# Kernel optimization log

Measured on AMD Instinct MI355X. Metric: run time of the kernel, lower is better.

## Reference

```python
"""Hybrid decoder block with parallel head groups (Hymba-style integration).

One pre-norm layer: a single combined input projection feeds two token mixers
side by side, (A) a short gated depthwise-convolution mixer (LFM2 / Hymba style)
and (B) native sparse attention (NSA: compressed-block, gathered top-k selected-block
and sliding-window branches, each with its own K/V, merged by sigmoid gates) using
ALiBi distance penalties. Each mixer output is RMS-normalised per head group,
concatenated and sent through one output projection, then a SwiGLU FFN, then a
final RMSNorm.

Inputs:  x (BATCH, SEQ, D_MODEL) float32 plus per-layer parameters stacked on a
leading DEPTH axis. Output: (BATCH, SEQ, D_MODEL).
"""
import jax, jax.numpy as jnp
from jax import lax
import numpy as np

D_MODEL = 1024
BATCH = 2
SEQ = 8192
DEPTH = 1

CONV_CH = D_MODEL // 2
CONV_K = 3
N_HEADS = 8
HEAD_DIM = (D_MODEL // 2) // N_HEADS
N_KV_HEADS = 2
GQA = N_HEADS // N_KV_HEADS
N_BRANCH = 3
CMP_BLOCK = 32
CMP_STRIDE = 16
CMP_HIDDEN = 256
SEL_BLOCK = 64
SEL_TOP = 16
WINDOW = 512
Q_BLOCK = 128
D_FF = ((8 * D_MODEL // 3 + 255) // 256) * 256
NORM_EPS = 1e-6


def _proj_sizes():
    kv = N_KV_HEADS * HEAD_DIM
    return [CONV_CH, CONV_CH, CONV_CH, N_HEADS * HEAD_DIM, kv, kv, kv, kv, kv, kv, N_HEADS * N_BRANCH]


def _split_points():
    return [int(v) for v in np.cumsum(_proj_sizes())[:-1]]


def _rmsnorm(x, g):
    xf = x.astype(jnp.float32)
    y = xf * lax.rsqrt(jnp.mean(xf * xf, axis=-1, keepdims=True) + NORM_EPS)
    return (y * g.astype(jnp.float32)).astype(x.dtype)


def _masked_softmax(s, mask):
    s = jnp.where(mask, s, -jnp.inf)
    m = jnp.max(s, axis=-1, keepdims=True)
    m = jnp.where(jnp.isfinite(m), m, 0.0)
    e = jnp.where(mask, jnp.exp(s - m), 0.0)
    return e / jnp.maximum(jnp.sum(e, axis=-1, keepdims=True), 1e-30)


def _alibi_slopes():
    h = jnp.arange(1, N_HEADS + 1, dtype=jnp.float32)
    return jnp.exp2(-8.0 * h / N_HEADS)


def _short_conv(b_gate, c_gate, h, conv_w):
    u = c_gate * h
    up = jnp.pad(u, ((0, 0), (CONV_K - 1, 0), (0, 0)))
    S = u.shape[1]
    conv = sum(conv_w[i] * up[:, i:i + S] for i in range(CONV_K))
    return b_gate * conv


def _compress(k, pos, w1, w2):
    B, S = k.shape[:2]
    nc = (S - CMP_BLOCK) // CMP_STRIDE + 1
    idx = CMP_STRIDE * jnp.arange(nc)[:, None] + jnp.arange(CMP_BLOCK)[None, :]
    blk = k[:, idx] + pos[None, None, :, None, :]
    blk = blk.transpose(0, 1, 3, 2, 4).reshape(B, nc, N_KV_HEADS, CMP_BLOCK * HEAD_DIM)
    return jax.nn.gelu(blk @ w1) @ w2


def _nsa(q, k_cmp, v_cmp, k_sel, v_sel, k_win, v_win, gates,
         k_cmp_pos, k_cmp_w1, k_cmp_w2, v_cmp_pos, v_cmp_w1, v_cmp_w2):
    B, S = q.shape[:2]
    f32 = jnp.float32
    scale = HEAD_DIM ** -0.5
    slopes = _alibi_slopes().reshape(N_KV_HEADS, GQA)[None, :, :, None, None]

    kc = _compress(k_cmp, k_cmp_pos, k_cmp_w1, k_cmp_w2)
    vc = _compress(v_cmp, v_cmp_pos, v_cmp_w1, v_cmp_w2)
    nc = kc.shape[1]
    c_start = CMP_STRIDE * jnp.arange(nc)
    c_end = c_start + CMP_BLOCK - 1

    n_sel = S // SEL_BLOCK
    n_top = min(SEL_TOP, n_sel)
    s_start = SEL_BLOCK * jnp.arange(n_sel)
    ov = jnp.minimum(c_end[:, None] + 1, s_start[None, :] + SEL_BLOCK) - jnp.maximum(c_start[:, None], s_start[None, :])
    overlap = jnp.clip(ov, 0).astype(f32) / CMP_BLOCK
    ks_blk = k_sel.reshape(B, n_sel, SEL_BLOCK, N_KV_HEADS, HEAD_DIM).transpose(0, 3, 1, 2, 4)
    vs_blk = v_sel.reshape(B, n_sel, SEL_BLOCK, N_KV_HEADS, HEAD_DIM).transpose(0, 3, 1, 2, 4)
    bi = jnp.arange(B)[:, None, None, None]
    ki = jnp.arange(N_KV_HEADS)[None, :, None, None]

    kw_pad = jnp.pad(k_win, ((0, 0), (WINDOW, 0), (0, 0), (0, 0)))
    vw_pad = jnp.pad(v_win, ((0, 0), (WINDOW, 0), (0, 0), (0, 0)))

    nq = S // Q_BLOCK
    qb = q.reshape(B, nq, Q_BLOCK, N_KV_HEADS, GQA, HEAD_DIM).transpose(1, 0, 2, 3, 4, 5)
    gb = gates.reshape(B, nq, Q_BLOCK, N_KV_HEADS, GQA, N_BRANCH).transpose(1, 0, 2, 3, 4, 5)
    starts = jnp.arange(nq, dtype=jnp.int32) * Q_BLOCK

    def block(args):
        qi, gi, q0 = args
        t = q0 + jnp.arange(Q_BLOCK, dtype=jnp.int32)

        dist_c = (t[:, None] - c_end[None, :]).astype(f32)
        s_c = jnp.einsum('bqkgd,bnkd->bkgqn', qi, kc).astype(f32) * scale - slopes * dist_c
        p_c = _masked_softmax(s_c, dist_c >= 0)
        o_c = jnp.einsum('bkgqn,bnkd->bqkgd', p_c.astype(vc.dtype), vc)

        imp = jnp.einsum('bkgqn,nj->bkqj', p_c, overlap)
        jblk = jnp.arange(n_sel)[None, :]
        imp = jnp.where(s_start[None, :] > t[:, None], -jnp.inf, imp)
        forced = (jblk == 0) | (jblk == (t[:, None] // SEL_BLOCK))
        imp = jnp.where(forced, jnp.inf, imp)
        _, idx = lax.top_k(imp, n_top)
        k_g = ks_blk[bi, ki, idx].reshape(B, N_KV_HEADS, Q_BLOCK, n_top * SEL_BLOCK, HEAD_DIM)
        v_g = vs_blk[bi, ki, idx].reshape(B, N_KV_HEADS, Q_BLOCK, n_top * SEL_BLOCK, HEAD_DIM)
        pos = (idx[..., None] * SEL_BLOCK + jnp.arange(SEL_BLOCK)).reshape(B, N_KV_HEADS, Q_BLOCK, n_top * SEL_BLOCK)
        dist_s = (t[None, None, :, None] - pos).astype(f32)[:, :, None]
        s_s = jnp.einsum('bqkgd,bkqmd->bkgqm', qi, k_g).astype(f32) * scale - slopes * dist_s
        p_s = _masked_softmax(s_s, dist_s >= 0)
        o_s = jnp.einsum('bkgqm,bkqmd->bqkgd', p_s.astype(v_g.dtype), v_g)

        kwi = lax.dynamic_slice_in_dim(kw_pad, q0, Q_BLOCK + WINDOW, axis=1)
        vwi = lax.dynamic_slice_in_dim(vw_pad, q0, Q_BLOCK + WINDOW, axis=1)
        kpos = q0 - WINDOW + jnp.arange(Q_BLOCK + WINDOW, dtype=jnp.int32)
        dist_w = t[:, None] - kpos[None, :]
        mask_w = (dist_w >= 0) & (dist_w < WINDOW) & (kpos[None, :] >= 0)
        s_w = jnp.einsum('bqkgd,bskd->bkgqs', qi, kwi).astype(f32) * scale - slopes * dist_w.astype(f32)
        p_w = _masked_softmax(s_w, mask_w)
        o_w = jnp.einsum('bkgqs,bskd->bqkgd', p_w.astype(vwi.dtype), vwi)

        return gi[..., 0:1] * o_c + gi[..., 1:2] * o_s + gi[..., 2:3] * o_w

    out = lax.map(block, (qb, gb, starts))
    return out.transpose(1, 0, 2, 3, 4, 5).reshape(B, S, N_HEADS * HEAD_DIM)


def setup_inputs(seed: int = 0) -> dict:
    key = jax.random.key(seed)
    ks = jax.random.split(key, 20)
    nrm = jax.random.normal
    d_in = sum(_proj_sizes())
    f = jnp.float32
    return {
        "x": nrm(ks[0], (BATCH, SEQ, D_MODEL), f),
        "norm1_g": 1.0 + 0.1 * nrm(ks[1], (DEPTH, D_MODEL), f),
        "w_in": nrm(ks[2], (DEPTH, D_MODEL, d_in), f) * D_MODEL ** -0.5,
        "conv_w": nrm(ks[3], (DEPTH, CONV_K, CONV_CH), f) * CONV_K ** -0.5,
        "k_cmp_pos": 0.1 * nrm(ks[4], (DEPTH, CMP_BLOCK, HEAD_DIM), f),
        "k_cmp_w1": nrm(ks[5], (DEPTH, CMP_BLOCK * HEAD_DIM, CMP_HIDDEN), f) * (CMP_BLOCK * HEAD_DIM) ** -0.5,
        "k_cmp_w2": nrm(ks[6], (DEPTH, CMP_HIDDEN, HEAD_DIM), f) * CMP_HIDDEN ** -0.5,
        "v_cmp_pos": 0.1 * nrm(ks[7], (DEPTH, CMP_BLOCK, HEAD_DIM), f),
        "v_cmp_w1": nrm(ks[8], (DEPTH, CMP_BLOCK * HEAD_DIM, CMP_HIDDEN), f) * (CMP_BLOCK * HEAD_DIM) ** -0.5,
        "v_cmp_w2": nrm(ks[9], (DEPTH, CMP_HIDDEN, HEAD_DIM), f) * CMP_HIDDEN ** -0.5,
        "gn_conv_g": 1.0 + 0.1 * nrm(ks[10], (DEPTH, CONV_CH), f),
        "gn_nsa_g": 1.0 + 0.1 * nrm(ks[11], (DEPTH, N_HEADS * HEAD_DIM), f),
        "w_out": nrm(ks[12], (DEPTH, CONV_CH + N_HEADS * HEAD_DIM, D_MODEL), f) * (CONV_CH + N_HEADS * HEAD_DIM) ** -0.5,
        "norm2_g": 1.0 + 0.1 * nrm(ks[13], (DEPTH, D_MODEL), f),
        "w_gate": nrm(ks[14], (DEPTH, D_MODEL, D_FF), f) * D_MODEL ** -0.5,
        "w_up": nrm(ks[15], (DEPTH, D_MODEL, D_FF), f) * D_MODEL ** -0.5,
        "w_down": nrm(ks[16], (DEPTH, D_FF, D_MODEL), f) * D_FF ** -0.5,
        "norm_f_g": 1.0 + 0.1 * nrm(ks[17], (D_MODEL,), f),
    }


def reference(x, norm1_g, w_in, conv_w, k_cmp_pos, k_cmp_w1, k_cmp_w2, v_cmp_pos, v_cmp_w1, v_cmp_w2,
              gn_conv_g, gn_nsa_g, w_out, norm2_g, w_gate, w_up, w_down, norm_f_g):
    h = x
    B, S, _ = x.shape
    for l in range(DEPTH):
        u = _rmsnorm(h, norm1_g[l])
        proj = u @ w_in[l]
        cb, cc, ch, q, kc, vc, ksl, vsl, kw, vw, g = jnp.split(proj, _split_points(), axis=-1)

        conv_out = _short_conv(cb, cc, ch, conv_w[l])

        kvs = lambda t_: t_.reshape(B, S, N_KV_HEADS, HEAD_DIM)
        qh = q.reshape(B, S, N_KV_HEADS, GQA, HEAD_DIM)
        gates = jax.nn.sigmoid(g.reshape(B, S, N_KV_HEADS, GQA, N_BRANCH))
        nsa_out = _nsa(qh, kvs(kc), kvs(vc), kvs(ksl), kvs(vsl), kvs(kw), kvs(vw), gates,
                       k_cmp_pos[l], k_cmp_w1[l], k_cmp_w2[l], v_cmp_pos[l], v_cmp_w1[l], v_cmp_w2[l])

        mixed = jnp.concatenate([_rmsnorm(conv_out, gn_conv_g[l]), _rmsnorm(nsa_out, gn_nsa_g[l])], axis=-1)
        h = h + mixed @ w_out[l]

        u2 = _rmsnorm(h, norm2_g[l])
        h = h + (jax.nn.silu(u2 @ w_gate[l]) * (u2 @ w_up[l])) @ w_down[l]
    return _rmsnorm(h, norm_f_g)
```

## Files before the change

kernel.hip:

```cpp
#include <hip/hip_runtime.h>
#include <cstdio>
#include <cstdint>
#include <cmath>
#define MK_SLOW_NSA 0
#define MK_SLOW_CMP 0
#define MK_FUSED 1
namespace pg8 {
#define PG8_LAS __attribute__((address_space(3)))
typedef unsigned short bf16_t;
typedef short bf16x8 __attribute__((ext_vector_type(8)));
typedef float f32x4 __attribute__((ext_vector_type(4)));
typedef unsigned u32x4 __attribute__((ext_vector_type(4)));
constexpr int BM = 256, BK = 64, HALF = 128, HTB = HALF * BK * 2  , STAGE_BYTES = 8 * HTB, NXCD = 8, WGM = 8;

__host__ __device__ __forceinline__ int lds_byte(int r, int c) { const int st = (r >> 4) * 2 + (c >> 5), rr = r & 15, cc = c & 31, ob = rr * 64 + cc * 2; return st * 1024 + (ob ^ (((ob >> 9) & 1) << 5)); }
__host__ __device__ __forceinline__ void stage_rc(int b, int& R, int& C) { const int st = b / 1024, sb = b % 1024, swz = sb ^ (((sb >> 9) & 1) << 5); R = (st >> 1) * 16 + swz / 64; C = (st & 1) * 32 + (swz % 64) / 2; }
__host__ __device__ __forceinline__ int perm32(int rho) { const int n = rho >> 4, i = rho & 15; return 8 * (i >> 2) + 4 * n + (i & 3); }

struct Unit { int pm, pn; };
struct Gemm { const bf16_t* A; const bf16_t* Bt; int M, N, K; };

struct StaticOrder {
    int nM, nN, nwg, G, c;
    __host__ __device__ void init(int M, int N, int G_, int c_) { nM = M / BM; nN = N / BM; nwg = nM * nN; G = G_; c = c_; }
    __host__ __device__ bool next(int i, Unit& u) const {
        const long L = (long)i * G + c; if (L >= nwg) return false;
        int wgid = (int)L; { const int q = nwg / NXCD, r = nwg % NXCD, xcd = wgid % NXCD, off = wgid / NXCD; wgid = (xcd < r ? xcd * (q + 1) : r * (q + 1) + (xcd - r) * q) + off; }
        const int nig = WGM * nN, gid = wgid / nig, fm = gid * WGM, gsz = (nM - fm) < WGM ? (nM - fm) : WGM;
        u.pm = fm + ((wgid % nig) % gsz); u.pn = (wgid % nig) / gsz; return true;
    }
    __device__ __forceinline__ void a_ready(const Unit&) const {}
    __device__ __forceinline__ void done(const Unit&) const {}
};

__device__ __forceinline__ unsigned cvt_pk_bf16(float lo, float hi) { unsigned r; asm volatile("v_cvt_pk_bf16_f32 %0, %1, %2" : "=v"(r) : "v"(lo), "v"(hi)); return r; }
typedef float f32x2 __attribute__((ext_vector_type(2)));
__device__ __forceinline__ f32x2 gelu_pk(f32x2 v) {
    const f32x2 av = __builtin_elementwise_abs(v), d = av * 0.2316418882f + 1.0f;
    f32x2 t; t.x = __builtin_amdgcn_rcpf(d.x); t.y = __builtin_amdgcn_rcpf(d.y);
    f32x2 q = t * 0.5307027145f + (-0.7265760135f); q = q * t + 0.7107068705f; q = q * t + (-0.142248368f); q = q * t + 0.127414796f; q = q * t;
    const f32x2 s = (v * v) * (-0.72134752044f);
    f32x2 e; e.x = __builtin_amdgcn_exp2f(s.x); e.y = __builtin_amdgcn_exp2f(s.y);
    const f32x2 m = v * (q * e), r = v - m;
    f32x2 o; o.x = v.x < 0.f ? m.x : r.x; o.y = v.y < 0.f ? m.y : r.y; return o;
}

template <int ACT  > struct EpiBf16 {
    static constexpr bool PERM = true, AFTER_DRAIN = false; static_assert(ACT == 0 || ACT == 1, "EpiBf16: ACT is 0 (none) or 1 (gelu_pk)");
    bf16_t* O; int ldc; const float* bias; int split_cols; size_t split_stride; float scale0;
    __device__ __forceinline__ void operator()(const f32x4 (&acc)[2][2][4][2], const Unit& u, int wr, int wc, int fr, int fq) const {
        const int row0 = u.pm * BM + wr * 64 + fr; int colt = u.pn * BM; bf16_t* base = O;
        float sc = 1.f; if (split_cols) { const int t = colt / split_cols; base += (size_t)t * split_stride; colt -= t * split_cols; if (t == 0) sc = scale0; }
        const int col0 = colt + wc * 32 + 8 * fq, bcol0 = u.pn * BM + wc * 32 + 8 * fq;
        f32x4 bv[2][2];
#pragma unroll
        for (int bj = 0; bj < 2; ++bj)
#pragma unroll
            for (int n = 0; n < 2; ++n) bv[bj][n] = bias ? *(const f32x4*)(bias + bcol0 + bj * HALF + 4 * n) : (f32x4){0.f, 0.f, 0.f, 0.f};
#pragma unroll
        for (int ai = 0; ai < 2; ++ai)
#pragma unroll
            for (int m = 0; m < 4; ++m) { bf16_t* rowp = base + (size_t)(row0 + ai * HALF + m * 16) * ldc + col0;
#pragma unroll
                for (int bj = 0; bj < 2; ++bj) { f32x4 v0 = acc[ai][bj][m][0] + bv[bj][0], v1 = acc[ai][bj][m][1] + bv[bj][1];
                    if (ACT == 1) { f32x2 a = gelu_pk((f32x2){v0[0], v0[1]}), b = gelu_pk((f32x2){v0[2], v0[3]}), c = gelu_pk((f32x2){v1[0], v1[1]}), d = gelu_pk((f32x2){v1[2], v1[3]});
                        v0 = (f32x4){a.x, a.y, b.x, b.y}; v1 = (f32x4){c.x, c.y, d.x, d.y}; }
                    v0 = v0 * sc; v1 = v1 * sc; u32x4 w; w.x = cvt_pk_bf16(v0[0], v0[1]); w.y = cvt_pk_bf16(v0[2], v0[3]); w.z = cvt_pk_bf16(v1[0], v1[1]); w.w = cvt_pk_bf16(v1[2], v1[3]);
                    *(u32x4*)(rowp + bj * HALF) = w; } }
    }
};

template <class Epi, class Sched, bool ALIGN_EPI = false, bool SP2 = false, bool SWAP = false>
__device__ __forceinline__ void gemm_phase(PG8_LAS unsigned char* lds, const Gemm g, const Sched& S, const Epi& E) {
    const int tid = threadIdx.x, wid = __builtin_amdgcn_readfirstlane(tid >> 6), lane = tid & 63, wr = wid >> 2, wc = wid & 3, fr = lane & 15, fq = lane >> 4;
    const int K = g.K, nt = K / BK;
    unsigned voffA[2], voffB[2];
#pragma unroll
    for (int i = 0; i < 2; ++i) { int R, C; stage_rc(tid * 16 + i * 8192, R, C); const int Rb = Epi::PERM ? ((R & ~31) + perm32(R & 31)) : R;
        voffA[i] = (unsigned)(R * K + C) * 2u; voffB[i] = (unsigned)(Rb * K + C) * 2u; }
    const size_t kstep = (size_t)(BK * 2);
    const size_t hstep = (size_t)HALF * K * 2;
    const size_t tstep = 2 * hstep;
    const unsigned ldsw = (unsigned)wid * 1024u;
    const int aoff = lds_byte(wr * 64 + fr, fq * 8), boff = lds_byte(wc * 32 + fr, fq * 8);
#define PG8_SA(b, h) (((b) * 2 + (h)) * HTB)
#define PG8_SB(b, h) ((4 + (b) * 2 + (h)) * HTB)
#define PG8_STAGE(bufoff, gbase, voff) do { _Pragma("unroll") for (int _i = 0; _i < 2; ++_i) \
        __builtin_amdgcn_global_load_lds((const unsigned*)((const char*)(gbase) + (voff)[_i]), (PG8_LAS unsigned*)(lds + (bufoff) + ldsw + _i * 8192), 16, 0, 0); } while (0)
#define PG8_LDA(dst, b, h) do { _Pragma("unroll") for (int m = 0; m < 4; ++m) _Pragma("unroll") for (int k = 0; k < 2; ++k) dst[m][k] = *(const PG8_LAS bf16x8*)(lds + PG8_SA(b, h) + aoff + m * 2048 + k * 1024); } while (0)
#define PG8_LDB(dst, b, h) do { _Pragma("unroll") for (int n = 0; n < 2; ++n) _Pragma("unroll") for (int k = 0; k < 2; ++k) dst[n][k] = *(const PG8_LAS bf16x8*)(lds + PG8_SB(b, h) + boff + n * 2048 + k * 1024); } while (0)
#define PG8_MMA(ai, bj, At, Bt) do { __builtin_amdgcn_s_setprio(1); _Pragma("unroll") for (int m = 0; m < 4; ++m) _Pragma("unroll") for (int n = 0; n < 2; ++n) _Pragma("unroll") for (int k = 0; k < 2; ++k) \
        acc[ai][bj][m][n] = SWAP ? __builtin_amdgcn_mfma_f32_16x16x32_bf16(At[m][k], Bt[n][k], acc[ai][bj][m][n], 0, 0, 0) : __builtin_amdgcn_mfma_f32_16x16x32_bf16(Bt[n][k], At[m][k], acc[ai][bj][m][n], 0, 0, 0); __builtin_amdgcn_s_setprio(0); } while (0)
#define PG8_WAIT_V(n) asm volatile("s_waitcnt vmcnt(" #n ")" ::: "memory")
#define PG8_WAIT_L(n) asm volatile("s_waitcnt lgkmcnt(" #n ")" ::: "memory")
#define PG8_BAR __builtin_amdgcn_s_barrier()
#define PG8_SCHED __builtin_amdgcn_sched_barrier(0)
    Unit cur, nxt; int ui = 0;
    if (!S.next(0, cur)) return;
    f32x4 acc[2][2][4][2];
#pragma unroll
    for (int a = 0; a < 2; ++a)
#pragma unroll
        for (int b = 0; b < 2; ++b)
#pragma unroll
            for (int m = 0; m < 4; ++m)
#pragma unroll
                for (int n = 0; n < 2; ++n) acc[a][b][m][n] = (f32x4){0.f, 0.f, 0.f, 0.f};
    bf16x8 At[4][2], B0[2][2], B1[2][2];
    const char* cA = (const char*)g.A + (size_t)cur.pm * tstep; const char* cB = (const char*)g.Bt + (size_t)cur.pn * tstep;
    S.a_ready(cur);
    if constexpr (SP2) {
        PG8_STAGE(PG8_SB(0, 0), cB, voffB); PG8_STAGE(PG8_SB(0, 1), cB + hstep, voffB); PG8_STAGE(PG8_SA(0, 0), cA, voffA); PG8_STAGE(PG8_SA(0, 1), cA + hstep, voffA);
        if (wr == 1) PG8_BAR;
        PG8_WAIT_V(2); PG8_BAR;
        PG8_STAGE(PG8_SB(1, 0), cB + kstep, voffB); PG8_STAGE(PG8_SA(1, 0), cA + kstep, voffA); PG8_STAGE(PG8_SB(1, 1), cB + hstep + kstep, voffB);
        PG8_WAIT_V(6); PG8_BAR;
    } else {
        PG8_STAGE(PG8_SB(0, 0), cB, voffB); PG8_STAGE(PG8_SA(0, 0), cA, voffA); PG8_STAGE(PG8_SB(0, 1), cB + hstep, voffB); PG8_STAGE(PG8_SA(0, 1), cA + hstep, voffA);
        if (wr == 1) PG8_BAR;
        PG8_WAIT_V(4); PG8_BAR;
        PG8_STAGE(PG8_SB(1, 0), cB + kstep, voffB); PG8_STAGE(PG8_SA(1, 0), cA + kstep, voffA); PG8_STAGE(PG8_SB(1, 1), cB + hstep + kstep, voffB);
        PG8_WAIT_V(6); PG8_BAR;
    }
    for (;;) {
        const bool has_next = S.next(ui + 1, nxt);
        const char* nA = has_next ? (const char*)g.A + (size_t)nxt.pm * tstep : cA; const char* nB = has_next ? (const char*)g.Bt + (size_t)nxt.pn * tstep : cB;
        for (int t = 0; t < nt; t += 2) {
            const bool last = (t == nt - 2);
            const char* a1 = cA + (size_t)(t + 1) * kstep;
            const char* a2 = last ? nA : cA + (size_t)(t + 2) * kstep; const char* b2 = last ? nB : cB + (size_t)(t + 2) * kstep;
            const char* a3 = a2 + kstep; const char* b3 = b2 + kstep;
            if (last && has_next) S.a_ready(nxt);
            if constexpr (SP2) {
            PG8_LDB(B0, 0, 0); PG8_LDB(B1, 0, 1); PG8_SCHED; PG8_LDA(At, 0, 0); PG8_STAGE(PG8_SA(1, 1), a1 + hstep, voffA);
            PG8_WAIT_V(8); PG8_WAIT_L(0); PG8_BAR; PG8_MMA(0, 0, At, B0); PG8_MMA(0, 1, At, B1); PG8_BAR; PG8_SCHED;
            PG8_LDA(At, 0, 1); PG8_STAGE(PG8_SB(0, 0), b2, voffB); PG8_STAGE(PG8_SB(0, 1), b2 + hstep, voffB); PG8_STAGE(PG8_SA(0, 0), a2, voffA);
            PG8_WAIT_V(8); PG8_WAIT_L(0); PG8_BAR; PG8_MMA(1, 0, At, B0); PG8_MMA(1, 1, At, B1); PG8_BAR; PG8_SCHED;
            PG8_LDB(B0, 1, 0); PG8_LDB(B1, 1, 1); PG8_SCHED; PG8_LDA(At, 1, 0); PG8_STAGE(PG8_SA(0, 1), a2 + hstep, voffA);
            PG8_WAIT_V(8); PG8_WAIT_L(0); PG8_BAR; PG8_MMA(0, 0, At, B0); PG8_MMA(0, 1, At, B1); PG8_BAR; PG8_SCHED;
            PG8_LDA(At, 1, 1); PG8_STAGE(PG8_SB(1, 0), b3, voffB); PG8_STAGE(PG8_SB(1, 1), b3 + hstep, voffB); PG8_STAGE(PG8_SA(1, 0), a3, voffA);
            PG8_WAIT_V(8); PG8_WAIT_L(0); PG8_BAR; PG8_MMA(1, 0, At, B0); PG8_MMA(1, 1, At, B1); PG8_BAR; PG8_SCHED;
            } else {
            PG8_LDB(B0, 0, 0); PG8_SCHED; PG8_LDA(At, 0, 0); PG8_STAGE(PG8_SA(1, 1), a1 + hstep, voffA);
            PG8_WAIT_L(8); PG8_BAR; PG8_WAIT_L(0); PG8_MMA(0, 0, At, B0); PG8_BAR; PG8_SCHED;
            PG8_LDB(B1, 0, 1); PG8_STAGE(PG8_SB(0, 0), b2, voffB);
            PG8_BAR; PG8_WAIT_L(0); PG8_MMA(0, 1, At, B1); PG8_BAR;
            PG8_LDA(At, 0, 1); PG8_STAGE(PG8_SA(0, 0), a2, voffA);
            PG8_BAR; PG8_WAIT_L(0); PG8_MMA(1, 0, At, B0); PG8_BAR; PG8_SCHED;
            PG8_STAGE(PG8_SB(0, 1), b2 + hstep, voffB);
            PG8_WAIT_V(6); PG8_BAR; PG8_MMA(1, 1, At, B1); PG8_BAR;
            PG8_LDB(B0, 1, 0); PG8_SCHED; PG8_LDA(At, 1, 0); PG8_STAGE(PG8_SA(0, 1), a2 + hstep, voffA);
            PG8_WAIT_L(8); PG8_BAR; PG8_WAIT_L(0); PG8_MMA(0, 0, At, B0); PG8_BAR; PG8_SCHED;
            PG8_LDB(B1, 1, 1); PG8_STAGE(PG8_SB(1, 0), b3, voffB);
            PG8_BAR; PG8_WAIT_L(0); PG8_MMA(0, 1, At, B1); PG8_BAR;
            PG8_LDA(At, 1, 1); PG8_STAGE(PG8_SA(1, 0), a3, voffA);
            PG8_BAR; PG8_WAIT_L(0); PG8_MMA(1, 0, At, B0); PG8_BAR; PG8_SCHED;
            PG8_STAGE(PG8_SB(1, 1), b3 + hstep, voffB);
            PG8_WAIT_V(6); PG8_BAR; PG8_MMA(1, 1, At, B1); PG8_BAR;
            }
        }
        if constexpr (ALIGN_EPI) { if (wr == 0) PG8_BAR; }
        if constexpr (!Epi::AFTER_DRAIN) { E(acc, cur, wr, wc, fr, fq); S.done(cur); }
        if (!has_next) break;
#pragma unroll
        for (int a = 0; a < 2; ++a)
#pragma unroll
            for (int b = 0; b < 2; ++b)
#pragma unroll
                for (int m = 0; m < 4; ++m)
#pragma unroll
                    for (int n = 0; n < 2; ++n) acc[a][b][m][n] = (f32x4){0.f, 0.f, 0.f, 0.f};
        cur = nxt; cA = nA; cB = nB; ++ui;
        if constexpr (ALIGN_EPI) { if (wr == 1) PG8_BAR; }
    }
    PG8_WAIT_V(0);
    if constexpr (!ALIGN_EPI) { if (wr == 0) PG8_BAR; }
    PG8_BAR;
    if constexpr (Epi::AFTER_DRAIN) { E.fused(acc, cur, wr, wc, fr, fq, lds, wid, lane); S.done(cur); }
#undef PG8_SA
#undef PG8_SB
#undef PG8_STAGE
#undef PG8_LDA
#undef PG8_LDB
#undef PG8_MMA
#undef PG8_WAIT_V
#undef PG8_WAIT_L
#undef PG8_BAR
#undef PG8_SCHED
}
}
#ifndef PG8_SP2
#define PG8_SP2 true
#endif

constexpr int NWAVES = 8;
constexpr int BATCH = 2, SEQ = 8192, M = BATCH * SEQ, DM = 1024, DIN = 2840, NPROJ = 3072, CC = 512, NH = 8, HD = 64, NKV = 2, GQ = 4;
constexpr int NCMP = 511, NCP = 512, NSEL = 128, NTOP = 16, WIN = 512, DFF = 2816, CMPH = 256, CMPK = 2048;
constexpr int SC_CB = 0, SC_CC = 512, SC_CH = 1024, SC_Q = 1536, SC_KC = 2048, SC_VC = 2176, SC_KS = 2304, SC_VS = 2432, SC_KW = 2560, SC_VW = 2688, SC_G = 2816;
constexpr float EPS = 1e-6f;
constexpr float LOG2E = 1.4426950408889634f;
constexpr float C2 = 0.125f * LOG2E;

constexpr size_t MiB = 1u << 20;
constexpr size_t WS_CTL = 0, CTL_ZERO_BYTES = 1 * MiB;
constexpr size_t WS_SSQ1 = 1 * MiB, WS_SSQ2 = 2 * MiB;
constexpr size_t WS_GATE = 3 * MiB;
constexpr size_t WS_KCMP = 5 * MiB, WS_VCMPT = 5 * MiB + 512 * 1024;
constexpr size_t WS_WIN = 6 * MiB, WS_WOUT = 12 * MiB, WS_WGU = 14 * MiB, WS_WDN = 25 * MiB;
constexpr size_t WS_CW1K = 30 * MiB + 512 * 1024, WS_CW1V = 31 * MiB + 512 * 1024, WS_CW2K = 32 * MiB + 512 * 1024, WS_CW2V = WS_CW2K + 32 * 1024;
constexpr size_t WS_C1P = WS_CW2K + 64 * 1024;
constexpr size_t WS_XN = 34 * MiB;
constexpr size_t WS_CB = 66 * MiB, WS_U = 82 * MiB, WS_Q = 98 * MiB, WS_KCVC = 114 * MiB, WS_KSKW = 122 * MiB, WS_VST = 130 * MiB, WS_VWT = 134 * MiB;
constexpr size_t WS_MIXED = 138 * MiB;
constexpr size_t WS_ACT = 66 * MiB;
constexpr size_t WS_NSAOUT = 170 * MiB, WS_ACMP = 202 * MiB, WS_HID = 220 * MiB, WS_COUT = 223 * MiB;
constexpr size_t WS_END = 256 * MiB;
constexpr int CW_TMO = 0, CW_CODE = 1, CW_BAR = 4096;

constexpr int RING_OFF = 0, RING_BYTES = 131072;
constexpr int LDSCTL_OFF = RING_BYTES, MISC_OFF = LDSCTL_OFF + 320;
constexpr int LDS_BYTES = 147456;

#define GAS __attribute__((address_space(1)))
#define LAS __attribute__((address_space(3)))
typedef unsigned short bf16;
typedef unsigned v4u __attribute__((ext_vector_type(4)));
typedef unsigned v2u __attribute__((ext_vector_type(2)));
typedef float f32x4 __attribute__((ext_vector_type(4)));
typedef short bf16x8 __attribute__((ext_vector_type(8)));
typedef GAS unsigned gu32;
#define RLX_AGENT __ATOMIC_RELAXED, __HIP_MEMORY_SCOPE_AGENT
#define LDS_WAIT() asm volatile("s_waitcnt lgkmcnt(0)" ::: "memory")
#define VM_WAIT() asm volatile("s_waitcnt vmcnt(0)" ::: "memory")
__device__ __forceinline__ unsigned f2bf(float f) { unsigned u = __builtin_bit_cast(unsigned, f); return (u + 0x7fffu + ((u >> 16) & 1u)) >> 16; }
__device__ __forceinline__ unsigned pk2(float lo, float hi) { return f2bf(lo) | (f2bf(hi) << 16); }
__device__ __forceinline__ float bf2f(unsigned b) { return __uint_as_float(b << 16); }
__device__ __forceinline__ float bflo(unsigned w) { return __uint_as_float(w << 16); }
__device__ __forceinline__ float bfhi(unsigned w) { return __uint_as_float(w & 0xffff0000u); }

#define XB_TMO      128
#define XB_XCNT(j)  (256  + 64 * (j))
#define XB_XSUB(j)  (1280 + 64 * (j))
#define XB_XGEN(j)  (2304 + 64 * (j))
#define XB_TOP      3328
#define XB_TOPGEN   3392
#define XCD_BAR_WORDS 3456
#define XB_SPIN_CAP (1u << 18)
__device__ __forceinline__ unsigned xb_ld(unsigned* p)              { return __hip_atomic_load(p, __ATOMIC_RELAXED, __HIP_MEMORY_SCOPE_AGENT); }
__device__ __forceinline__ unsigned xb_add(unsigned* p, unsigned v) { return __hip_atomic_fetch_add(p, v, __ATOMIC_RELAXED, __HIP_MEMORY_SCOPE_AGENT); }
__device__ __forceinline__ unsigned xb_xcc_id() { return (unsigned)__builtin_amdgcn_s_getreg((3 << 11) | 20) & 0xFu; }
#define XB_SPIN(cond, bar) do { unsigned _sp = 0; while (cond) { __builtin_amdgcn_s_sleep(1); \
    if ((++_sp & 255u) == 0u) { if (xb_ld(&(bar)[XB_TMO])) break; if (_sp > XB_SPIN_CAP) { atomicAdd(&(bar)[XB_TMO], 1u); break; } } } } while (0)
struct XcdBarrier { unsigned* bar; unsigned x; volatile LAS unsigned* st; };
__device__ __forceinline__ XcdBarrier xcd_barrier_post(unsigned* bar, volatile LAS unsigned* st) {
    XcdBarrier b; b.bar = bar; b.x = xb_xcc_id(); b.st = st;
    if (threadIdx.x == 0) (void)xb_add(&bar[XB_XCNT(b.x)], 1u);
    return b;
}
__device__ __forceinline__ void xcd_barrier_complete(unsigned* bar, unsigned x, unsigned& nloc, unsigned& nx) {
    const unsigned G = gridDim.x * gridDim.y * gridDim.z;
    unsigned sum, cnt, mine, sp = 0u;
    for (;;) {
        sum = 0u; cnt = 0u; mine = 0u;
#pragma unroll
        for (unsigned j = 0; j < 16; ++j) { const unsigned c = xb_ld(&bar[XB_XCNT(j)]); sum += c; cnt += (c > 0u) ? 1u : 0u; mine = (j == x) ? c : mine; }
        if (sum == G) break;
        __builtin_amdgcn_s_sleep(1);
        if ((++sp & 255u) == 0u) { if (xb_ld(&bar[XB_TMO])) break; if (sp > XB_SPIN_CAP) { atomicAdd(&bar[XB_TMO], 1u); break; } }
    }
    nloc = mine > 0u ? mine : 1u; nx = cnt > 0u ? cnt : 1u;
}
__device__ __forceinline__ void xcd_barrier(const XcdBarrier& b) {
    asm volatile("s_waitcnt vmcnt(0)" ::: "memory");
    __syncthreads();
    if (threadIdx.x == 0) {
        unsigned* bar = b.bar;
        __builtin_amdgcn_s_waitcnt(0);
        unsigned nloc = b.st[0], nx = b.st[1];
        if (nloc == 0u) { xcd_barrier_complete(bar, b.x, nloc, nx); b.st[0] = nloc; b.st[1] = nx; }
        const unsigned old = xb_add(&bar[XB_XSUB(b.x)], 1u);
        const unsigned gen = old / nloc;
        if (old + 1u == (gen + 1u) * nloc) {
            __builtin_amdgcn_fence(__ATOMIC_RELEASE, "agent");
            asm volatile("s_waitcnt vmcnt(0)" ::: "memory");
            const unsigned og = xb_add(&bar[XB_TOP], 1u);
            const unsigned tg = og / nx;
            if (og + 1u == (tg + 1u) * nx) xb_add(&bar[XB_TOPGEN], 1u);
            else XB_SPIN(xb_ld(&bar[XB_TOPGEN]) == tg, bar);
            __builtin_amdgcn_fence(__ATOMIC_ACQUIRE, "agent");
            xb_add(&bar[XB_XGEN(b.x)], 1u);
            asm volatile("s_waitcnt vmcnt(0)" ::: "memory");
        } else {
            XB_SPIN(xb_ld(&bar[XB_XGEN(b.x)]) == gen, bar);
            __builtin_amdgcn_fence(__ATOMIC_ACQUIRE, "agent");
            asm volatile("s_waitcnt vmcnt(0)" ::: "memory");
        }
    }
    __syncthreads();
}

struct Frame {
    LAS unsigned char* lds;
    volatile LAS unsigned* MISC;
    gu32* ctl;
    int tid, lane, wave;
    int vcu, G;
    const float* in[18];
    float* out; unsigned char* ws;
};
__device__ __forceinline__ float wave_sum(float v) {
#pragma unroll
    for (int o = 1; o < 64; o <<= 1) v += __shfl_xor(v, o);
    return v;
}

namespace pg8 {
struct EpiInProj {
    static constexpr bool PERM = true, AFTER_DRAIN = false;
    bf16_t *CB, *U, *Q, *KCVC, *KSKW; float* GATE;
    __device__ __forceinline__ void operator()(const f32x4 (&acc)[2][2][4][2], const Unit& u, int wr, int wc, int fr, int fq) const {
        const int row0 = u.pm * BM + wr * 64 + fr; const int pn = u.pn;
        if (pn >= 2 && pn <= 5) {
#pragma unroll
            for (int ai = 0; ai < 2; ++ai)
#pragma unroll
                for (int m = 0; m < 4; ++m) { bf16_t* rowp = U + (size_t)(row0 + ai * HALF + m * 16) * 512 + (pn - 2) * 128 + wc * 32 + 8 * fq;
                    const f32x4 v0 = acc[ai][0][m][0] * acc[ai][1][m][0], v1 = acc[ai][0][m][1] * acc[ai][1][m][1];
                    u32x4 w; w.x = cvt_pk_bf16(v0[0], v0[1]); w.y = cvt_pk_bf16(v0[2], v0[3]); w.z = cvt_pk_bf16(v1[0], v1[1]); w.w = cvt_pk_bf16(v1[2], v1[3]);
                    *(u32x4*)rowp = w; }
        } else if (pn == 11) {
            if (wc == 0 && fq < 3) {
#pragma unroll
                for (int ai = 0; ai < 2; ++ai)
#pragma unroll
                    for (int m = 0; m < 4; ++m) { float* gp = GATE + (size_t)(row0 + ai * HALF + m * 16) * 32 + 8 * fq;
#pragma unroll
                        for (int n = 0; n < 2; ++n) { const f32x4 v = acc[ai][0][m][n]; f32x4 o;
#pragma unroll
                            for (int i = 0; i < 4; ++i) o[i] = __builtin_amdgcn_rcpf(1.0f + __builtin_amdgcn_exp2f(-v[i] * 1.4426950408889634f));
                            *(f32x4*)(gp + 4 * n) = o; } }
            }
        } else {
            bf16_t* base; int ld, coff; float sc = 1.f;
            if (pn < 2) { base = CB; ld = 512; coff = pn * 256; }
            else if (pn < 8) { base = Q; ld = 512; coff = (pn - 6) * 256; sc = 0.125f * 1.4426950408889634f; }
            else if (pn == 8) { base = KCVC; ld = 256; coff = 0; }
            else { base = KSKW; ld = 256; coff = 0; }
#pragma unroll
            for (int ai = 0; ai < 2; ++ai)
#pragma unroll
                for (int m = 0; m < 4; ++m) { bf16_t* rowp = base + (size_t)(row0 + ai * HALF + m * 16) * ld + coff + wc * 32 + 8 * fq;
#pragma unroll
                    for (int bj = 0; bj < 2; ++bj) { const f32x4 v0 = acc[ai][bj][m][0] * sc, v1 = acc[ai][bj][m][1] * sc;
                        u32x4 w; w.x = cvt_pk_bf16(v0[0], v0[1]); w.y = cvt_pk_bf16(v0[2], v0[3]); w.z = cvt_pk_bf16(v1[0], v1[1]); w.w = cvt_pk_bf16(v1[2], v1[3]);
                        *(u32x4*)(rowp + bj * HALF) = w; } }
        }
    }
};
struct EpiVT {
    static constexpr bool PERM = false, AFTER_DRAIN = false;
    bf16_t *VST, *VWT;
    __device__ __forceinline__ void operator()(const f32x4 (&acc)[2][2][4][2], const Unit& u, int wr, int wc, int fr, int fq) const {
#pragma unroll
        for (int ai = 0; ai < 2; ++ai) {
            const int tok0 = u.pm * BM + ai * HALF + wr * 64; const int b = tok0 / 8192, blk = (tok0 % 8192) / 64;
#pragma unroll
            for (int bj = 0; bj < 2; ++bj)
#pragma unroll
                for (int n = 0; n < 2; ++n) { const int col = wc * 32 + n * 16 + fr, g = col >> 6, d = col & 63;
                    bf16_t* dp = (bj ? VWT : VST) + ((size_t)(((b * 2 + g) * 128 + blk) * 64 + d)) * 64 + 8 * (fq & 1) + 4 * (fq >> 1);
#pragma unroll
                    for (int m = 0; m < 4; ++m) { const f32x4 v = acc[ai][bj][m][n]; typedef unsigned u32x2 __attribute__((ext_vector_type(2)));
                        u32x2 w; w.x = cvt_pk_bf16(v[0], v[1]); w.y = cvt_pk_bf16(v[2], v[3]); *(u32x2*)(dp + 16 * m) = w; } }
        }
    }
};
struct EpiOutProj {
    static constexpr bool PERM = false, AFTER_DRAIN = false;
    const float* X; float* H; bf16_t* HBF; float* SSQ;
    __device__ __forceinline__ void operator()(const f32x4 (&acc)[2][2][4][2], const Unit& u, int wr, int wc, int fr, int fq) const {
        const int col0 = u.pn * BM + wc * 32 + 4 * fq;
#pragma unroll
        for (int ai = 0; ai < 2; ++ai)
#pragma unroll
            for (int m = 0; m < 4; ++m) { const int row = u.pm * BM + ai * HALF + wr * 64 + m * 16 + fr; const size_t off = (size_t)row * 1024 + col0; float s = 0.f;
#pragma unroll
                for (int bj = 0; bj < 2; ++bj)
#pragma unroll
                    for (int n = 0; n < 2; ++n) { const f32x4 h = *(const f32x4*)(X + off + bj * HALF + n * 16) + acc[ai][bj][m][n];
                        *(f32x4*)(H + off + bj * HALF + n * 16) = h; typedef unsigned u32x2 __attribute__((ext_vector_type(2)));
                        u32x2 w; w.x = cvt_pk_bf16(h[0], h[1]); w.y = cvt_pk_bf16(h[2], h[3]); *(u32x2*)(HBF + off + bj * HALF + n * 16) = w;
                        s += (h[0] * h[0] + h[1] * h[1]) + (h[2] * h[2] + h[3] * h[3]); }
                s += __shfl_xor(s, 16); s += __shfl_xor(s, 32);
                if (fq == 0) SSQ[(size_t)row * 16 + u.pn * 4 + wc] = s;
                asm volatile("" ::: "memory"); }
    }
};
struct EpiDown {
    static constexpr bool PERM = false, AFTER_DRAIN = false;
    float* H; float* SSQ;
    __device__ __forceinline__ void operator()(const f32x4 (&acc)[2][2][4][2], const Unit& u, int wr, int wc, int fr, int fq) const {
        const int col0 = u.pn * BM + wc * 32 + 4 * fq;
#pragma unroll
        for (int ai = 0; ai < 2; ++ai)
#pragma unroll
            for (int m = 0; m < 4; ++m) { const int row = u.pm * BM + ai * HALF + wr * 64 + m * 16 + fr; const size_t off = (size_t)row * 1024 + col0; float s = 0.f;
#pragma unroll
                for (int bj = 0; bj < 2; ++bj)
#pragma unroll
                    for (int n = 0; n < 2; ++n) { const f32x4 h = *(const f32x4*)(H + off + bj * HALF + n * 16) + acc[ai][bj][m][n];
                        *(f32x4*)(H + off + bj * HALF + n * 16) = h;
                        s += (h[0] * h[0] + h[1] * h[1]) + (h[2] * h[2] + h[3] * h[3]); }
                s += __shfl_xor(s, 16); s += __shfl_xor(s, 32);
                if (fq == 0) SSQ[(size_t)row * 16 + u.pn * 4 + wc] = s;
                asm volatile("" ::: "memory"); }
    }
};
struct EpiSwiGLU {
    static constexpr bool PERM = true, AFTER_DRAIN = false;
    const float* SSQ; bf16_t* ACT;
    __device__ __forceinline__ void operator()(const f32x4 (&acc)[2][2][4][2], const Unit& u, int wr, int wc, int fr, int fq) const {
        const int row0 = u.pm * BM + wr * 64 + fr;
#pragma unroll
        for (int ai = 0; ai < 2; ++ai)
#pragma unroll
            for (int m = 0; m < 4; ++m) { const int row = row0 + ai * HALF + m * 16; const f32x4* sp = (const f32x4*)(SSQ + (size_t)row * 16);
                const f32x4 a = sp[0], b = sp[1], c = sp[2], d = sp[3];
                const float ss = ((a[0] + a[1]) + (a[2] + a[3])) + ((b[0] + b[1]) + (b[2] + b[3])) + ((c[0] + c[1]) + (c[2] + c[3])) + ((d[0] + d[1]) + (d[2] + d[3]));
                const float rs = 1.0f / sqrtf(ss * (1.0f / 1024.0f) + 1e-6f);
                float o[8];
#pragma unroll
                for (int n = 0; n < 2; ++n)
#pragma unroll
                    for (int i = 0; i < 4; ++i) { const float g = acc[ai][0][m][n][i] * rs, up = acc[ai][1][m][n][i] * rs;
                        o[4 * n + i] = g * __builtin_amdgcn_rcpf(1.0f + __builtin_amdgcn_exp2f(-g * 1.4426950408889634f)) * up; }
                u32x4 w; w.x = cvt_pk_bf16(o[0], o[1]); w.y = cvt_pk_bf16(o[2], o[3]); w.z = cvt_pk_bf16(o[4], o[5]); w.w = cvt_pk_bf16(o[6], o[7]);
                *(u32x4*)(ACT + (size_t)row * 2816 + u.pn * 128 + wc * 32 + 8 * fq) = w;
                asm volatile("" ::: "memory"); }
    }
};
struct OrderInA { StaticOrder S;
    __device__ bool next(int i, Unit& u) const { const bool ok = S.next(i, u); if (ok && u.pn == 10) u.pn = 11; return ok; }
    __device__ __forceinline__ void a_ready(const Unit&) const {}
    __device__ __forceinline__ void done(const Unit&) const {} };
struct OrderInB { int G, c;
    __device__ bool next(int i, Unit& u) const { const int L = i * G + (c + G - (192 % G)) % G; if (L >= 64) return false; u.pm = L; u.pn = 10; return true; }
    __device__ __forceinline__ void a_ready(const Unit&) const {}
    __device__ __forceinline__ void done(const Unit&) const {} };
}

__device__ __forceinline__ void p0_item(const float* W, int N, int k0, int n0, int nvalid, const float* gk, bf16* WT, int ldw, int drow0, LAS float* scr, int lane) {
#pragma unroll 8
    for (int i = 0; i < 32; ++i) { const int kk = 2 * i + (lane >> 5), n = lane & 31;
        float v = (n < nvalid) ? W[(size_t)(k0 + kk) * N + n0 + n] : 0.f; if (gk) v *= gk[k0 + kk]; scr[kk * 33 + n] = v; }
    LDS_WAIT(); asm volatile("" ::: "memory");
    const int c = lane & 7;
#pragma unroll
    for (int j = 0; j < 4; ++j) { const int n = (lane >> 3) + 8 * j; const LAS float* s = scr + (8 * c) * 33 + n;
        v4u o; o.x = pk2(s[0 * 33], s[1 * 33]); o.y = pk2(s[2 * 33], s[3 * 33]); o.z = pk2(s[4 * 33], s[5 * 33]); o.w = pk2(s[6 * 33], s[7 * 33]);
        *(GAS v4u*)(WT + (size_t)(drow0 + n) * ldw + k0 + 8 * c) = o; }
    LDS_WAIT(); asm volatile("" ::: "memory");
}
__device__ __forceinline__ int win_dst_row(int n0) {
    if (n0 < SC_CC) return n0;
    if (n0 < SC_CH) { const int c = n0 - SC_CC; return 256 * (2 + (c >> 7)) + (c & 127); }
    if (n0 < SC_Q) { const int c = n0 - SC_CH; return 256 * (2 + (c >> 7)) + 128 + (c & 127); }
    if (n0 < SC_VS) return n0;
    if (n0 < SC_KW) return n0 + 128;
    if (n0 < SC_VW) return n0 - 128;
    return n0;
}
__device__ __forceinline__ void rms_row_to_bf16(const float* xrow, const float* g, bf16* orow, int lane) {
    const GAS f32x4* xr = (const GAS f32x4*)xrow + lane; const GAS f32x4* gr = (const GAS f32x4*)g + lane;
    f32x4 v[4]; float s = 0.f;
#pragma unroll
    for (int j = 0; j < 4; ++j) { v[j] = xr[64 * j]; s += (v[j].x * v[j].x + v[j].y * v[j].y) + (v[j].z * v[j].z + v[j].w * v[j].w); }
    const float r = 1.0f / sqrtf(wave_sum(s) * (1.0f / 1024.0f) + EPS);
    GAS unsigned long long* o8 = (GAS unsigned long long*)orow + lane;
#pragma unroll
    for (int j = 0; j < 4; ++j) { const f32x4 gv = gr[64 * j];
        o8[64 * j] = (unsigned long long)pk2(v[j].x * r * gv.x, v[j].y * r * gv.y) | ((unsigned long long)pk2(v[j].z * r * gv.z, v[j].w * r * gv.w) << 32); }
}
__device__ __forceinline__ void p0_prologue(Frame& F) {
    LAS float* scr = (LAS float*)(F.lds + RING_OFF + F.wave * 16384);
    const int gw = F.vcu * NWAVES + F.wave, NGW = F.G * NWAVES;
    bf16* WIN_T = (bf16*)(F.ws + WS_WIN); bf16* WOUT_T = (bf16*)(F.ws + WS_WOUT); bf16* WGU_T = (bf16*)(F.ws + WS_WGU); bf16* WDN_T = (bf16*)(F.ws + WS_WDN);
    constexpr int I_IN = 16 * 89, I_OUT = 16 * 32, I_G = 16 * 88, I_U = 16 * 88, I_DN = 44 * 32, I_C1 = 32 * 8, I_C2 = 4 * 2, I_Z = 448, I_P = 128;
    constexpr int NITEMS = I_IN + I_OUT + I_G + I_U + I_DN + 2 * I_C1 + 2 * I_C2 + I_Z + I_P;
    for (int it = gw; it < NITEMS; it += NGW) {
        int r = it;
        if (r < I_IN) { const int kb = r / 89, nb = r % 89, n0 = 32 * nb; p0_item(F.in[2], DIN, 64 * kb, n0, min(32, DIN - n0), nullptr, WIN_T, 1024, win_dst_row(n0), scr, F.lane); continue; } r -= I_IN;
        if (r < I_OUT) { const int kb = r / 32, nb = r % 32; p0_item(F.in[12], 1024, 64 * kb, 32 * nb, 32, nullptr, WOUT_T, 1024, 32 * nb, scr, F.lane); continue; } r -= I_OUT;
        if (r < I_G) { const int kb = r / 88, nb = r % 88, n0 = 32 * nb; p0_item(F.in[14], DFF, 64 * kb, n0, 32, F.in[13], WGU_T, 1024, 256 * (n0 >> 7) + (n0 & 127), scr, F.lane); continue; } r -= I_G;
        if (r < I_U) { const int kb = r / 88, nb = r % 88, n0 = 32 * nb; p0_item(F.in[15], DFF, 64 * kb, n0, 32, F.in[13], WGU_T, 1024, 256 * (n0 >> 7) + 128 + (n0 & 127), scr, F.lane); continue; } r -= I_U;
        if (r < I_DN) { const int kb = r / 32, nb = r % 32; p0_item(F.in[16], 1024, 64 * kb, 32 * nb, 32, nullptr, WDN_T, DFF, 32 * nb, scr, F.lane); continue; } r -= I_DN;
        if (r < I_C1) { const int kb = r / 8, nb = r % 8; p0_item(F.in[5], CMPH, 64 * kb, 32 * nb, 32, nullptr, (bf16*)(F.ws + WS_CW1K), CMPK, 32 * nb, scr, F.lane); continue; } r -= I_C1;
        if (r < I_C1) { const int kb = r / 8, nb = r % 8; p0_item(F.in[8], CMPH, 64 * kb, 32 * nb, 32, nullptr, (bf16*)(F.ws + WS_CW1V), CMPK, 32 * nb, scr, F.lane); continue; } r -= I_C1;
        if (r < I_C2) { const int kb = r / 2, nb = r % 2; p0_item(F.in[6], HD, 64 * kb, 32 * nb, 32, nullptr, (bf16*)(F.ws + WS_CW2K), CMPH, 32 * nb, scr, F.lane); continue; } r -= I_C2;
        if (r < I_C2) { const int kb = r / 2, nb = r % 2; p0_item(F.in[9], HD, 64 * kb, 32 * nb, 32, nullptr, (bf16*)(F.ws + WS_CW2V), CMPH, 32 * nb, scr, F.lane); continue; } r -= I_C2;
        if (r < I_Z) { GAS v4u* z = (GAS v4u*)(WIN_T + (size_t)2848 * 1024) + (size_t)r * 64 + F.lane; *z = (v4u){0u, 0u, 0u, 0u}; continue; } r -= I_Z;
        { const int kv = r >> 6, ch = (r >> 2) & 15, cg = r & 3, col = 64 * cg + F.lane; const float* pos = F.in[kv ? 7 : 4]; const float* w1 = F.in[kv ? 8 : 5]; float a = 0.f;
#pragma unroll 16
          for (int k = 128 * ch; k < 128 * ch + 128; ++k) a = fmaf(pos[k], w1[(size_t)k * CMPH + col], a);
          ((float*)(F.ws + WS_C1P))[(kv * 16 + ch) * 256 + col] = a; }
    }
    for (int m = gw; m < M; m += NGW) rms_row_to_bf16(F.in[0] + (size_t)m * DM, F.in[1], (bf16*)(F.ws + WS_XN) + (size_t)m * DM, F.lane);
}

__device__ __forceinline__ void conv_token(const bf16* CB, const bf16* U, const float* cw, const float* gn, bf16* MIXED, int m, int lane) {
    const int t = m & (SEQ - 1);
    const v4u cb = *(const GAS v4u*)(CB + (size_t)m * 512 + 8 * lane);
    const v4u u2 = *(const GAS v4u*)(U + (size_t)m * 512 + 8 * lane);
    v4u u1 = (v4u){0u, 0u, 0u, 0u}, u0 = (v4u){0u, 0u, 0u, 0u};
    if (t >= 1) u1 = *(const GAS v4u*)(U + (size_t)(m - 1) * 512 + 8 * lane);
    if (t >= 2) u0 = *(const GAS v4u*)(U + (size_t)(m - 2) * 512 + 8 * lane);
    float y[8]; float s = 0.f;
#pragma unroll
    for (int i = 0; i < 4; ++i) {
        const int c = 8 * lane + 2 * i;
        const float a0 = cw[c] * bflo(u0[i]) + cw[512 + c] * bflo(u1[i]) + cw[1024 + c] * bflo(u2[i]);
        const float a1 = cw[c + 1] * bfhi(u0[i]) + cw[512 + c + 1] * bfhi(u1[i]) + cw[1024 + c + 1] * bfhi(u2[i]);
        y[2 * i] = bflo(cb[i]) * a0; y[2 * i + 1] = bfhi(cb[i]) * a1; s += y[2 * i] * y[2 * i] + y[2 * i + 1] * y[2 * i + 1];
    }
    const float r = 1.0f / sqrtf(wave_sum(s) * (1.0f / 512.0f) + EPS);
    v4u o;
#pragma unroll
    for (int i = 0; i < 4; ++i) { const int c = 8 * lane + 2 * i; o[i] = pk2(y[2 * i] * r * gn[c], y[2 * i + 1] * r * gn[c + 1]); }
    *(GAS v4u*)(MIXED + (size_t)m * 1024 + 8 * lane) = o;
}
__device__ __forceinline__ void final_row(const float* H, const float* SSQ, const float* g, float* out, int m, int lane) {
    const GAS f32x4* sp = (const GAS f32x4*)(SSQ + (size_t)m * 16);
    const f32x4 a = sp[0], b = sp[1], c = sp[2], d = sp[3];
    const float ss = ((a[0] + a[1]) + (a[2] + a[3])) + ((b[0] + b[1]) + (b[2] + b[3])) + ((c[0] + c[1]) + (c[2] + c[3])) + ((d[0] + d[1]) + (d[2] + d[3]));
    const float r = 1.0f / sqrtf(ss * (1.0f / 1024.0f) + EPS);
    const GAS f32x4* hr = (const GAS f32x4*)(H + (size_t)m * DM) + lane; const GAS f32x4* gr = (const GAS f32x4*)g + lane; GAS f32x4* o = (GAS f32x4*)(out + (size_t)m * DM) + lane;
    f32x4 v[4];
#pragma unroll
    for (int j = 0; j < 4; ++j) v[j] = hr[64 * j];
#pragma unroll
    for (int j = 0; j < 4; ++j) o[64 * j] = v[j] * r * gr[64 * j];
}

namespace slow {
__device__ __forceinline__ float wave_max(float v) {
#pragma unroll
    for (int o = 1; o < 64; o <<= 1) v = fmaxf(v, __shfl_xor(v, o));
    return v;
}
__device__ __forceinline__ int kslot(int k) { return 16 * (k >> 4) + 8 * ((k >> 2) & 1) + (k & 3) + 4 * ((k & 15) >> 3); }
template <int EPI>
__global__ void __launch_bounds__(256) gemm_f32(const float* A, int lda, const float* Bm, int ldb, float* C, int ldc, int Mr, int N, int K) {
    __shared__ float As[16][68];
    __shared__ float Bs[16][68];
    const int tid = threadIdx.x, tx = tid & 15, ty = tid >> 4;
    const int m0 = blockIdx.y * 64, n0 = blockIdx.x * 64;
    float acc[4][4];
#pragma unroll
    for (int i = 0; i < 4; ++i)
#pragma unroll
        for (int j = 0; j < 4; ++j) acc[i][j] = 0.f;
    const int ar = tid >> 2, ak = (tid & 3) * 4;
    const int bk = tid >> 4, bc = (tid & 15) * 4;
    for (int k0 = 0; k0 < K; k0 += 16) {
        float4 av = make_float4(0.f, 0.f, 0.f, 0.f), bv = make_float4(0.f, 0.f, 0.f, 0.f);
        if (m0 + ar < Mr) av = *(const float4*)(A + (size_t)(m0 + ar) * lda + k0 + ak);
        if (n0 + bc < N) bv = *(const float4*)(Bm + (size_t)(k0 + bk) * ldb + n0 + bc);
        __syncthreads();
        As[ak + 0][ar] = av.x; As[ak + 1][ar] = av.y; As[ak + 2][ar] = av.z; As[ak + 3][ar] = av.w;
        *(float4*)&Bs[bk][bc] = bv;
        __syncthreads();
#pragma unroll
        for (int k = 0; k < 16; ++k) {
            const float4 a = *(const float4*)&As[k][ty * 4];
            const float4 b = *(const float4*)&Bs[k][tx * 4];
            const float aa[4] = {a.x, a.y, a.z, a.w}, bb[4] = {b.x, b.y, b.z, b.w};
#pragma unroll
            for (int i = 0; i < 4; ++i)
#pragma unroll
                for (int j = 0; j < 4; ++j) acc[i][j] = fmaf(aa[i], bb[j], acc[i][j]);
        }
    }
#pragma unroll
    for (int i = 0; i < 4; ++i) {
        const int r = m0 + ty * 4 + i;
        if (r >= Mr) continue;
#pragma unroll
        for (int j = 0; j < 4; ++j) {
            const int c = n0 + tx * 4 + j;
            if (c >= N) continue;
            float v = acc[i][j];
            if (EPI == 1) v = 0.5f * v * (1.0f + tanhf(0.7978845608028654f * (v + 0.044715f * v * v * v)));
            C[(size_t)r * ldc + c] = v;
        }
    }
}
__global__ void cmp_gather_k(const bf16* KCVC, int coloff, const float* pos, float* A) {
    const size_t idx = (size_t)blockIdx.x * blockDim.x + threadIdx.x;
    if (idx >= (size_t)BATCH * NCMP * NKV * CMPK) return;
    const int kk = (int)(idx % CMPK); const int r = (int)(idx / CMPK);
    const int h = r % NKV, n = (r / NKV) % NCMP, b = r / (NKV * NCMP);
    const int l = kk / HD, d = kk % HD;
    A[idx] = bf2f(KCVC[(size_t)(b * SEQ + 16 * n + l) * 256 + coloff + h * HD + d]) + pos[l * HD + d];
}
__global__ void cmp_pack_k(const float* COUT, int isV, bf16* dst) {
    const int idx = blockIdx.x * blockDim.x + threadIdx.x;
    if (idx >= BATCH * NKV * NCP * HD) return;
    const int d = idx % HD, n = (idx / HD) % NCP, h = (idx / (HD * NCP)) % NKV, b = idx / (HD * NCP * NKV);
    const float v = (n < NCMP) ? COUT[(size_t)((b * NCMP + n) * NKV + h) * HD + d] : 0.f;
    if (!isV) dst[(size_t)((b * NKV + h) * NCP + n) * HD + d] = (bf16)f2bf(v);
    else dst[(size_t)((b * NKV + h) * HD + d) * NCP + (n & ~63) + kslot(n & 63)] = (bf16)f2bf(v);
}
__device__ __forceinline__ float block_reduce(float v, bool is_max, float* red) {
    const int tid = threadIdx.x;
    v = is_max ? wave_max(v) : wave_sum(v);
    __syncthreads();
    if ((tid & 63) == 0) red[tid >> 6] = v;
    __syncthreads();
    float r = red[0];
    for (int i = 1; i < 4; ++i) r = is_max ? fmaxf(r, red[i]) : r + red[i];
    return r;
}
__device__ void softmax4(float* sc, int ld, int n, float* red) {
    const int tid = threadIdx.x;
    for (int h = 0; h < 4; ++h) {
        float m = -INFINITY;
        for (int i = tid; i < n; i += 256) m = fmaxf(m, sc[h * ld + i]);
        m = block_reduce(m, true, red);
        if (!(m > -INFINITY)) m = 0.f;
        float s = 0.f;
        for (int i = tid; i < n; i += 256) { const float v = sc[h * ld + i]; const float e = (v > -INFINITY) ? exp2f(v - m) : 0.f; sc[h * ld + i] = e; s += e; }
        s = block_reduce(s, false, red);
        const float inv = 1.0f / fmaxf(s, 1e-30f);
        for (int i = tid; i < n; i += 256) sc[h * ld + i] *= inv;
        __syncthreads();
    }
}
__global__ void __launch_bounds__(256) nsa_k(const bf16* Q, const bf16* KCMP, const bf16* VCMPT, const bf16* KSKW, const bf16* VST, const bf16* VWT, const float* GATE, float* out) {
    __shared__ float q[4][64];
    __shared__ float sc[4][1024];
    __shared__ float imp[128];
    __shared__ int sel[16];
    __shared__ float red[4];
    __shared__ float oacc[4][64];
    const int tid = threadIdx.x;
    const int g = blockIdx.x % NKV, m = blockIdx.x / NKV, t = m % SEQ, b = m / SEQ;
    { const int h = tid >> 6, d = tid & 63; q[h][d] = bf2f(Q[(size_t)m * 512 + (g * GQ + h) * HD + d]); oacc[h][d] = 0.f; }
    __syncthreads();
    float slope[4];
#pragma unroll
    for (int h = 0; h < 4; ++h) slope[h] = exp2f(-(float)(g * GQ + h + 1)) * LOG2E;
    float gate[3];
    { const int h = tid >> 6;
#pragma unroll
      for (int br = 0; br < 3; ++br) gate[br] = GATE[(size_t)m * 32 + (g * GQ + h) * 3 + br]; }
    const bf16* kcb = KCMP + (size_t)(b * NKV + g) * NCP * HD; const bf16* vcb = VCMPT + (size_t)(b * NKV + g) * HD * NCP;
    for (int i = tid; i < 4 * 512; i += 256) {
        const int h = i >> 9, n = i & 511; float s = -INFINITY;
        if (n < NCMP && 16 * n + 31 <= t) {
            const bf16* kr = kcb + (size_t)n * HD; float a = 0.f;
            for (int d = 0; d < 64; ++d) a += q[h][d] * bf2f(kr[d]);
            s = a - slope[h] * (float)(t - (16 * n + 31));
        }
        sc[h][n] = s;
    }
    __syncthreads();
    softmax4(&sc[0][0], 1024, 512, red);
    { const int h = tid >> 6, d = tid & 63; float a = 0.f;
      for (int n = 0; n < NCMP; ++n) { if (16 * n + 31 > t) break; a += sc[h][n] * bf2f(vcb[(size_t)d * NCP + (n & ~63) + kslot(n & 63)]); }
      oacc[h][d] += gate[0] * a; }
    if (tid < 128) {
        const int j = tid; float a = 0.f;
        for (int h = 0; h < 4; ++h)
            for (int n = 4 * j - 1; n <= 4 * j + 3; ++n) {
                if (n < 0 || n >= NCMP) continue;
                const int lo = max(16 * n, 64 * j), hi = min(16 * n + 32, 64 * j + 64);
                a += sc[h][n] * ((float)max(hi - lo, 0) / 32.0f);
            }
        if (64 * j > t) a = -INFINITY;
        if (j == 0 || j == t / 64) a = INFINITY;
        imp[j] = a;
    }
    __syncthreads();
    if (tid < 128) {
        const int j = tid; const float v = imp[j]; int rank = 0;
        for (int i = 0; i < 128; ++i) { const float u = imp[i]; rank += (u > v || (u == v && i < j)) ? 1 : 0; }
        if (rank < NTOP) sel[rank] = j;
    }
    __syncthreads();
    for (int i = tid; i < 4 * 1024; i += 256) {
        const int h = i >> 10, mm = i & 1023; const int pos = sel[mm >> 6] * 64 + (mm & 63); float s = -INFINITY;
        if (pos <= t) {
            const bf16* kr = KSKW + (size_t)(b * SEQ + pos) * 256 + g * HD; float a = 0.f;
            for (int d = 0; d < 64; ++d) a += q[h][d] * bf2f(kr[d]);
            s = a - slope[h] * (float)(t - pos);
        }
        sc[h][mm] = s;
    }
    __syncthreads();
    softmax4(&sc[0][0], 1024, 1024, red);
    { const int h = tid >> 6, d = tid & 63; float a = 0.f;
      for (int mm = 0; mm < 1024; ++mm) { const int blk = sel[mm >> 6], k = mm & 63; if (blk * 64 + k > t) continue;
          a += sc[h][mm] * bf2f(VST[((size_t)((b * NKV + g) * 128 + blk) * 64 + d) * 64 + kslot(k)]); }
      oacc[h][d] += gate[1] * a; }
    __syncthreads();
    for (int i = tid; i < 4 * 512; i += 256) {
        const int h = i >> 9, mm = i & 511; const int pos = t - 511 + mm; float s = -INFINITY;
        if (pos >= 0) {
            const bf16* kr = KSKW + (size_t)(b * SEQ + pos) * 256 + 128 + g * HD; float a = 0.f;
            for (int d = 0; d < 64; ++d) a += q[h][d] * bf2f(kr[d]);
            s = a - slope[h] * (float)(t - pos);
        }
        sc[h][mm] = s;
    }
    __syncthreads();
    softmax4(&sc[0][0], 1024, 512, red);
    { const int h = tid >> 6, d = tid & 63; float a = 0.f;
      for (int mm = 0; mm < 512; ++mm) { const int pos = t - 511 + mm; if (pos < 0) continue;
          a += sc[h][mm] * bf2f(VWT[((size_t)((b * NKV + g) * 128 + (pos >> 6)) * 64 + d) * 64 + kslot(pos & 63)]); }
      oacc[h][d] += gate[2] * a;
      out[(size_t)m * 512 + (g * GQ + h) * HD + d] = oacc[h][d]; }
}
__global__ void rms_bf16_k(const float* in, const float* g, bf16* MIXED) {
    const int w = (blockIdx.x * blockDim.x + threadIdx.x) >> 6, lane = threadIdx.x & 63;
    if (w >= M) return;
    const float* x = in + (size_t)w * 512; float v[8]; float s = 0.f;
#pragma unroll
    for (int i = 0; i < 8; ++i) { v[i] = x[8 * lane + i]; s += v[i] * v[i]; }
    const float r = 1.0f / sqrtf(wave_sum(s) * (1.0f / 512.0f) + EPS);
    v4u o;
#pragma unroll
    for (int i = 0; i < 4; ++i) o[i] = pk2(v[2 * i] * r * g[8 * lane + 2 * i], v[2 * i + 1] * r * g[8 * lane + 2 * i + 1]);
    *(v4u*)(MIXED + (size_t)w * 1024 + 512 + 8 * lane) = o;
}
}

namespace cmp {
using f32x16 = __attribute__((ext_vector_type(16))) float;
constexpr int L_X = 0, X_ROWS = 544, L_G = X_ROWS * 128, G_LD = 528  , L_END = L_G + 32 * G_LD;
static_assert(L_END <= RING_BYTES, "cmp LDS map");
struct Ctx { const bf16* KCVC; const bf16 *W1K, *W1V, *W2K, *W2V; const float* C1P; bf16* KCMP; bf16* VCMPT; };
__device__ __forceinline__ float gelu_tanh(float v) {
    const float u = 0.7978845608028654f * (v + 0.044715f * v * v * v);
    return v * __builtin_amdgcn_rcpf(1.0f + __builtin_amdgcn_exp2f(-2.0f * LOG2E * u));
}
__device__ __forceinline__ void cmp_unit(const Ctx& C, LAS unsigned char* lds, int u) {
    const int tid = threadIdx.x, lane = tid & 63, wave = __builtin_amdgcn_readfirstlane(tid >> 6), r32 = lane & 31, hi = lane >> 5;
    const int rt = u & 15, g = (u >> 4) & 1, b = (u >> 5) & 1, kv = u >> 6; const int n0 = 32 * rt;
    { const bf16* src = C.KCVC + ((size_t)b * SEQ + 16 * n0) * 256 + kv * 128 + g * 64;
      for (int q = tid; q < 528 * 8; q += 512) { const int tok = q >> 3, c8 = q & 7; const v4u v = *(const GAS v4u*)(src + (size_t)tok * 256 + c8 * 8);
          const int rho = (tok & 15) * 34 + (tok >> 4); *(LAS v4u*)(lds + L_X + rho * 128 + ((c8 ^ ((rho >> 1) & 7)) << 4)) = v; } }
    __syncthreads();
    f32x16 acc;
#pragma unroll
    for (int i = 0; i < 16; ++i) acc[i] = 0.f;
    const bf16* wrow = (kv ? C.W1V : C.W1K) + (size_t)(32 * wave + r32) * CMPK + 8 * hi;
#pragma unroll 1
    for (int l = 0; l < 32; ++l) {
        const int rho = (l & 15) * 34 + r32 + (l >> 4); const int swz = (rho >> 1) & 7; LAS const unsigned char* xr = lds + L_X + rho * 128;
#pragma unroll
        for (int dq = 0; dq < 4; ++dq) {
            const bf16x8 a = *(const LAS bf16x8*)(xr + (((2 * dq + hi) ^ swz) << 4));
            const bf16x8 bw = *(const GAS bf16x8*)(wrow + l * 64 + dq * 16);
            acc = __builtin_amdgcn_mfma_f32_32x32x16_bf16(a, bw, acc, 0, 0, 0);
        }
    }
    { const int col = 32 * wave + r32; float c1 = 0.f;
#pragma unroll
      for (int j = 0; j < 16; ++j) c1 += C.C1P[(kv * 16 + j) * 256 + col];
#pragma unroll
      for (int i = 0; i < 16; ++i) { const int n = (i & 3) + 8 * (i >> 2) + 4 * hi; *(LAS bf16*)(lds + L_G + n * G_LD + col * 2) = (bf16)f2bf(gelu_tanh(acc[i] + c1)); } }
    __syncthreads();
    if (wave < 2) {
        f32x16 o;
#pragma unroll
        for (int i = 0; i < 16; ++i) o[i] = 0.f;
        const bf16* w2 = (kv ? C.W2V : C.W2K) + (size_t)(32 * wave + r32) * CMPH + 8 * hi;
#pragma unroll 4
        for (int s = 0; s < 16; ++s) {
            const bf16x8 a = *(const LAS bf16x8*)(lds + L_G + r32 * G_LD + (16 * s + 8 * hi) * 2);
            const bf16x8 bw = *(const GAS bf16x8*)(w2 + 16 * s);
            o = __builtin_amdgcn_mfma_f32_32x32x16_bf16(a, bw, o, 0, 0, 0);
        }
        const int d = 32 * wave + r32;
        if (kv == 0) { bf16* dst = C.KCMP + ((size_t)(b * NKV + g) * NCP + n0) * HD + d;
#pragma unroll
            for (int i = 0; i < 16; ++i) { const int n = (i & 3) + 8 * (i >> 2) + 4 * hi; dst[(size_t)n * HD] = (n0 + n < NCMP) ? (bf16)f2bf(o[i]) : (bf16)0; } }
        else { bf16* dst = C.VCMPT + ((size_t)(b * NKV + g) * HD + d) * NCP + n0;
#pragma unroll
            for (int hf = 0; hf < 2; ++hf) { float v[8];
#pragma unroll
                for (int j = 0; j < 8; ++j) { const int i = 8 * hf + j; const int n = (i & 3) + 8 * (i >> 2) + 4 * hi; v[j] = (n0 + n < NCMP) ? o[i] : 0.f; }
                v4u w; w.x = pk2(v[0], v[1]); w.y = pk2(v[2], v[3]); w.z = pk2(v[4], v[5]); w.w = pk2(v[6], v[7]);
                *(GAS v4u*)(dst + 16 * hf + 8 * hi) = w; } }
    }
    __syncthreads();
}
}

namespace nsa {
using f32x16 = __attribute__((ext_vector_type(16))) float;
typedef float f32x2_t __attribute__((ext_vector_type(2))); typedef __bf16 bf16x2_t __attribute__((ext_vector_type(2)));
__device__ __forceinline__ unsigned cvtpk(float lo, float hi) { f32x2_t v = {lo, hi}; bf16x2_t b = __builtin_convertvector(v, bf16x2_t); return __builtin_bit_cast(unsigned, b); }
constexpr int L_KV = 0, L_IMP = 65536, IMP_LD = 132, L_SELM = L_IMP + 64 * IMP_LD * 4, L_UNION = L_SELM + 1024, L_SSQ = L_UNION + 64, L_END = L_SSQ + 128;
constexpr int OUTS_LD = 520;
static_assert(L_END <= RING_BYTES && 32 * OUTS_LD * 2 <= 65536, "nsa LDS map");

__device__ __forceinline__ float half_max(float m) { auto rr = __builtin_amdgcn_permlane32_swap(__float_as_uint(m), __float_as_uint(m), false, false); return fmaxf(__uint_as_float(rr[0]), __uint_as_float(rr[1])); }
__device__ __forceinline__ float half_sum(float m) { auto rr = __builtin_amdgcn_permlane32_swap(__float_as_uint(m), __float_as_uint(m), false, false); return __uint_as_float(rr[0]) + __uint_as_float(rr[1]); }

template <bool HASV> __device__ __forceinline__ void stage_dma(LAS unsigned char* kb, const bf16* k, int ks, const bf16* v, int vs, int wg, int lane) {
#pragma unroll
    for (int i = 0; i < 2; ++i) { const int row = 16 * wg + 8 * i + (lane >> 3), c8 = (lane & 7) ^ ((row >> 1) & 7);
        __builtin_amdgcn_global_load_lds((const GAS unsigned*)(k + (size_t)row * ks + c8 * 8), (LAS unsigned*)(kb + (16 * wg + 8 * i) * 128), 16, 0, 0);
        if (HASV) __builtin_amdgcn_global_load_lds((const GAS unsigned*)(v + (size_t)row * vs + c8 * 8), (LAS unsigned*)(kb + 8192 + (16 * wg + 8 * i) * 128), 16, 0, 0); }
}

template <bool DO_PV, bool DO_IMP>
__device__ __forceinline__ void step32(LAS const unsigned char* kb, int kt, const bf16x8 (&qf)[4], const int (&off)[4], float sl, float b0, int klo, int rng, bool need_mask,
                                       float& m, float& l, f32x16 (&O)[2], int hi, LAS float* improw, int jb, float invl, bool impw) {
    f32x16 p;
#pragma unroll
    for (int i = 0; i < 16; ++i) p[i] = 0.f;
#pragma unroll
    for (int s = 0; s < 4; ++s) { const bf16x8 k0 = *(const LAS bf16x8*)(kb + kt * 4096 + off[s]); p = __builtin_amdgcn_mfma_f32_32x32x16_bf16(k0, qf[s], p, 0, 0, 0); }
    const float NEG = -INFINITY;
    float rm = NEG;
#pragma unroll
    for (int i = 0; i < 16; ++i) {
        const int c = (i & 3) + 8 * (i >> 2) + 32 * kt;
        float a = fmaf(sl, (float)c, p[i]);
        if (need_mask) { if ((unsigned)(c + 4 * hi - klo) > (unsigned)rng) a = NEG; }
        p[i] = a; rm = fmaxf(rm, a);
    }
    const float sl4 = sl * (float)(4 * hi);
    rm = half_max(rm + sl4);
    const float mn = fmaxf(m, rm + b0);
    if (__any(mn > m)) {
        const float alpha = __builtin_amdgcn_exp2f(m - mn);
        l *= alpha;
        if (DO_PV) {
#pragma unroll
            for (int i = 0; i < 16; ++i) { O[0][i] *= alpha; O[1][i] *= alpha; }
        }
        m = mn;
    }
    const float mb = m - b0 - sl4;
    float ps = 0.f;
#pragma unroll
    for (int i = 0; i < 16; ++i) { p[i] = __builtin_amdgcn_exp2f(p[i] - mb); ps += p[i]; }
    l += ps;
    if (DO_IMP) {
#pragma unroll
        for (int gq = 0; gq < 4; ++gq) {
            float bb = 0.5f * p[4 * gq + 3] * invl; float aa = (p[4 * gq] + p[4 * gq + 1] + p[4 * gq + 2]) * invl + bb;
            aa += __shfl_xor(aa, 1); aa += __shfl_xor(aa, 2); bb += __shfl_xor(bb, 1); bb += __shfl_xor(bb, 2);
            if (impw) { const int j = jb + 8 * kt + 2 * gq + hi; (void)__hip_atomic_fetch_add(improw + j, aa, __ATOMIC_RELAXED, __HIP_MEMORY_SCOPE_WORKGROUP); (void)__hip_atomic_fetch_add(improw + j + 1, bb, __ATOMIC_RELAXED, __HIP_MEMORY_SCOPE_WORKGROUP); }
        }
    }
    if (DO_PV) {
#pragma unroll
        for (int k2 = 0; k2 < 2; ++k2) {
            v4u pw;
#pragma unroll
            for (int j = 0; j < 4; ++j) pw[j] = cvtpk(p[8 * k2 + 2 * j], p[8 * k2 + 2 * j + 1]);
            const bf16x8 pf = __builtin_bit_cast(bf16x8, pw);
            const bf16x8 v0 = *(const LAS bf16x8*)(kb + 8192 + off[2 * kt + k2]);
            const bf16x8 v1 = *(const LAS bf16x8*)(kb + 8192 + 4096 + off[2 * kt + k2]);
            O[0] = __builtin_amdgcn_mfma_f32_32x32x16_bf16(v0, pf, O[0], 0, 0, 0);
            O[1] = __builtin_amdgcn_mfma_f32_32x32x16_bf16(v1, pf, O[1], 0, 0, 0);
        }
    }
}

enum { MODE_CMP1 = 0, MODE_CMP2 = 1, MODE_SEL = 2, MODE_WIN = 3 };
struct Ctx {
    const bf16 *Q, *KCMP, *VCMPT, *KSKW, *VST, *VWT; const float* GATE; const float* gn; bf16* MIXED;
};

__device__ __forceinline__ void nsa_unit(const Ctx& C, LAS unsigned char* lds, int b, int t0) {
    const int tid = threadIdx.x, lane = tid & 63, wave = __builtin_amdgcn_readfirstlane(tid >> 6), g = wave >> 2, gtid = tid & 255;
    const int r32 = lane & 31, hi = lane >> 5, qq = r32 >> 2, hq = r32 & 3;
    const int tq = 8 * (wave & 3) + qq, t = t0 + tq, hh = g * 4 + hq;
    const size_t mrow = (size_t)b * SEQ + t;
    const float slope2 = __builtin_amdgcn_exp2f(-(float)(hh + 1)) * LOG2E;
    LAS unsigned char* kv = lds + L_KV + g * 32768;
    LAS float* IMP = (LAS float*)(lds + L_IMP);
    LAS unsigned* SELM = (LAS unsigned*)(lds + L_SELM);
    LAS unsigned* UNI = (LAS unsigned*)(lds + L_UNION);
    LAS float* SSQ = (LAS float*)(lds + L_SSQ);
    int off[4];
#pragma unroll
    for (int s = 0; s < 4; ++s) off[s] = r32 * 128 + (((2 * s + hi) ^ ((r32 >> 1) & 7)) << 4);
    bf16x8 qf[4];
    { const bf16* qp = C.Q + mrow * 512 + hh * 64 + 8 * hi;
#pragma unroll
      for (int s = 0; s < 4; ++s) qf[s] = *(const GAS bf16x8*)(qp + 16 * s); }
    float gate[3];
#pragma unroll
    for (int br = 0; br < 3; ++br) gate[br] = C.GATE[mrow * 32 + hh * 3 + br];
    for (int i = tid; i < 64 * IMP_LD; i += 512) IMP[i] = 0.f;
    if (tid < 32) SSQ[tid] = 0.f;
    if (tid < 8) UNI[tid] = 0u;
    f32x16 OT[2];
#pragma unroll
    for (int i = 0; i < 16; ++i) { OT[0][i] = 0.f; OT[1][i] = 0.f; }
    const int pair = g * 32 + tq;
    LAS float* improw = IMP + pair * IMP_LD;

    const bf16* kcb = C.KCMP + (size_t)(b * NKV + g) * NCP * HD; const bf16* vcb = C.VCMPT + (size_t)(b * NKV + g) * HD * NCP;
    const bf16* ksb = C.KSKW + (size_t)b * SEQ * 256 + g * 64; const bf16* kwb = ksb + 128;
    const bf16* vsb = C.VST + (size_t)(b * NKV + g) * 128 * 4096; const bf16* vwb = C.VWT + (size_t)(b * NKV + g) * 128 * 4096;
    const int nlim = (t >= 31) ? ((t - 31) >> 4) : -1;
    const int ntc = (t0 >> 10) + 1;
    const int jcur = t0 >> 6;
    unsigned selw[4] = {0u, 0u, 0u, 0u};
    float m_c = -1e30f, invl_c = 0.f;

#define NSA_BRANCH(MODE, TRIPS, NEXT_EXPR, KPTR, KSTR, VPTR, VSTR, MASKCODE, GATEV)                                                                  \
    {                                                                                                                                                \
        constexpr bool HASV = (MODE != MODE_CMP1);                                                                                                   \
        float m_ = (MODE == MODE_CMP2) ? m_c : -1e30f, l_ = 0.f; f32x16 O[2];                                                                        \
        _Pragma("unroll") for (int i = 0; i < 16; ++i) { O[0][i] = 0.f; O[1][i] = 0.f; }                                                             \
        const int trips_ = (TRIPS); int it_ = 0; int cur_ = -1, nxt_ = -1, ni_ = 0;                                                                  \
        if (trips_ > 0) { NEXT_EXPR; }                                                                                                               \
        if (nxt_ >= 0) { const int x = nxt_; stage_dma<HASV>(kv, KPTR, KSTR, VPTR, VSTR, wave & 3, lane); }                                           \
        asm volatile("s_waitcnt vmcnt(0)" ::: "memory"); __syncthreads();                                                                            \
        for (; it_ < trips_; ++it_) {                                                                                                                \
            cur_ = nxt_; ni_ = it_ + 1; if (ni_ < trips_) { NEXT_EXPR; } else nxt_ = -1;                                                             \
            if (nxt_ >= 0) { const int x = nxt_; stage_dma<HASV>(kv + (ni_ & 1) * 16384, KPTR, KSTR, VPTR, VSTR, wave & 3, lane); }                   \
            if (cur_ >= 0) { const int x = cur_; float sl, b0; int klo, khi; MASKCODE;                                                               \
                int rng = khi - klo; if (rng < 0) { klo = 1 << 20; rng = 0; }                                                                        \
                const bool skip = (MODE == MODE_SEL) && !__any(klo == 0);                                                                            \
                if (!skip) { const bool nm = __any(klo > 0 || rng < 63); LAS const unsigned char* kb_ = kv + (it_ & 1) * 16384;                      \
                    step32<HASV, MODE == MODE_CMP2>(kb_, 0, qf, off, sl, b0, klo, rng, nm, m_, l_, O, hi, improw, 16 * x, invl_c, hq == 0); \
                    step32<HASV, MODE == MODE_CMP2>(kb_, 1, qf, off, sl, b0, klo, rng, nm, m_, l_, O, hi, improw, 16 * x, invl_c, hq == 0); } } \
            asm volatile("s_waitcnt vmcnt(0)" ::: "memory"); __syncthreads();                                                                        \
        }                                                                                                                                            \
        const float lt = half_sum(l_);                                                                                                               \
        if (MODE == MODE_CMP1) { m_c = m_; invl_c = lt > 0.f ? 1.0f / lt : 0.f; }                                                                    \
        else { const float sc = (lt > 0.f) ? (GATEV) / lt : 0.f;                                                                                     \
            _Pragma("unroll") for (int i = 0; i < 16; ++i) { OT[0][i] += sc * O[0][i]; OT[1][i] += sc * O[1][i]; } }                                 \
    }

#define CMP_MASK sl = 16.0f * slope2; b0 = slope2 * (float)(1024 * x + 31 - t); klo = 0; khi = min(63, nlim - 64 * x);
    NSA_BRANCH(MODE_CMP1, ntc, nxt_ = ntc - 1 - ni_, kcb + (size_t)x * 64 * 64, 64, vcb + x * 64, NCP, CMP_MASK, 0.f)
    NSA_BRANCH(MODE_CMP2, ntc, nxt_ = ntc - 1 - ni_, kcb + (size_t)x * 64 * 64, 64, vcb + x * 64, NCP, CMP_MASK, gate[0])
#undef CMP_MASK
    {
        const int pr = tid >> 3, sub = tid & 7; const int tqq = t0 + (pr & 31);
        const LAS float* row = IMP + pr * IMP_LD + sub * 16;
        unsigned key[16]; unsigned validm = 0u;
#pragma unroll
        for (int k = 0; k < 16; ++k) { const int j = sub * 16 + k; unsigned bits = __float_as_uint(row[k]);
            if (j == 0 || j == (tqq >> 6)) bits = 0x7f800000u;
            const bool valid = (64 * j <= tqq);
            key[k] = valid ? ((bits & 0xffffff80u) | (unsigned)(127 - j)) : 0u; validm |= (valid ? 1u : 0u) << k; }
        unsigned T = 0u;
        for (int bit = 30; bit >= 0; --bit) { const unsigned cand = T | (1u << bit); int cnt = 0;
#pragma unroll
            for (int k = 0; k < 16; ++k) cnt += (key[k] >= cand) ? 1 : 0;
            cnt += __shfl_xor(cnt, 1); cnt += __shfl_xor(cnt, 2); cnt += __shfl_xor(cnt, 4);
            if (cnt >= NTOP) T = cand; }
        unsigned sm = 0u;
#pragma unroll
        for (int k = 0; k < 16; ++k) sm |= ((key[k] >= T) ? 1u : 0u) << k;
        sm &= validm;
        ((LAS unsigned short*)SELM)[pr * 8 + sub] = (unsigned short)sm;
        (void)__hip_atomic_fetch_or(UNI + (pr >> 5) * 4 + (sub >> 1), sm << (16 * (sub & 1)), __ATOMIC_RELAXED, __HIP_MEMORY_SCOPE_WORKGROUP);
    }
    __syncthreads();
    {
#pragma unroll
        for (int w = 0; w < 4; ++w) selw[w] = SELM[pair * 4 + w];
        unsigned u0[4], u1[4];
#pragma unroll
        for (int w = 0; w < 4; ++w) { u0[w] = (unsigned)__builtin_amdgcn_readfirstlane(UNI[w]); u1[w] = (unsigned)__builtin_amdgcn_readfirstlane(UNI[4 + w]); }
        const int c0 = __builtin_popcount(u0[0]) + __builtin_popcount(u0[1]) + __builtin_popcount(u0[2]) + __builtin_popcount(u0[3]);
        const int c1 = __builtin_popcount(u1[0]) + __builtin_popcount(u1[1]) + __builtin_popcount(u1[2]) + __builtin_popcount(u1[3]);
        unsigned mw[4];
#pragma unroll
        for (int w = 0; w < 4; ++w) mw[w] = g ? u1[w] : u0[w];
#define SEL_NEXT { if (mw[3]) { const int bq = 31 - __builtin_clz(mw[3]); mw[3] &= ~(1u << bq); nxt_ = 96 + bq; } else if (mw[2]) { const int bq = 31 - __builtin_clz(mw[2]); mw[2] &= ~(1u << bq); nxt_ = 64 + bq; } \
            else if (mw[1]) { const int bq = 31 - __builtin_clz(mw[1]); mw[1] &= ~(1u << bq); nxt_ = 32 + bq; } else if (mw[0]) { const int bq = 31 - __builtin_clz(mw[0]); mw[0] &= ~(1u << bq); nxt_ = bq; } else nxt_ = -1; }
#define SEL_MASK sl = slope2; b0 = slope2 * (float)(64 * x - t); { const unsigned wsel = (x < 32) ? selw[0] : (x < 64) ? selw[1] : (x < 96) ? selw[2] : selw[3]; \
            const bool fl = (wsel >> (x & 31)) & 1u; klo = 0; khi = fl ? ((x == (t >> 6)) ? (t & 63) : 63) : -1; }
        NSA_BRANCH(MODE_SEL, max(c0, c1), SEL_NEXT, ksb + (size_t)x * 64 * 256, 256, vsb + (size_t)x * 4096, 64, SEL_MASK, gate[1])
#undef SEL_NEXT
#undef SEL_MASK
    }
    {
        const int nwin = min(9, jcur + 1);
#define WIN_MASK sl = slope2; b0 = slope2 * (float)(64 * x - t); klo = max(0, t - 511 - 64 * x); khi = min(63, t - 64 * x);
        NSA_BRANCH(MODE_WIN, nwin, nxt_ = jcur - ni_, kwb + (size_t)x * 64 * 256, 256, vwb + (size_t)x * 4096, 64, WIN_MASK, gate[2])
#undef WIN_MASK
    }
#undef NSA_BRANCH
    {
        float ss = 0.f;
#pragma unroll
        for (int i = 0; i < 16; ++i) ss += OT[0][i] * OT[0][i] + OT[1][i] * OT[1][i];
        ss += __shfl_xor(ss, 1); ss += __shfl_xor(ss, 2); ss = half_sum(ss);
        if (hq == 0 && hi == 0) (void)__hip_atomic_fetch_add(SSQ + tq, ss, __ATOMIC_RELAXED, __HIP_MEMORY_SCOPE_WORKGROUP);
        __syncthreads();
        const float r = 1.0f / sqrtf(SSQ[tq] * (1.0f / 512.0f) + EPS);
        LAS bf16* outs = (LAS bf16*)(lds + L_KV);
#pragma unroll
        for (int d0 = 0; d0 < 2; ++d0)
#pragma unroll
            for (int gq = 0; gq < 4; ++gq) { v2u w; w.x = cvtpk(OT[d0][4 * gq] * r, OT[d0][4 * gq + 1] * r); w.y = cvtpk(OT[d0][4 * gq + 2] * r, OT[d0][4 * gq + 3] * r);
                *(LAS v2u*)(outs + tq * OUTS_LD + hh * 64 + 32 * d0 + 8 * gq + 4 * hi) = w; }
        __syncthreads();
#pragma unroll
        for (int i = 0; i < 4; ++i) { const int id = tid + 512 * i, row = id >> 6, c = id & 63;
            const v4u v = *(const LAS v4u*)(outs + row * OUTS_LD + 8 * c); const f32x4 g0 = *(const GAS f32x4*)(C.gn + 8 * c), g1 = *(const GAS f32x4*)(C.gn + 8 * c + 4);
            v4u o; o.x = pk2(bflo(v.x) * g0[0], bfhi(v.x) * g0[1]); o.y = pk2(bflo(v.y) * g0[2], bfhi(v.y) * g0[3]); o.z = pk2(bflo(v.z) * g1[0], bfhi(v.z) * g1[1]); o.w = pk2(bflo(v.w) * g1[2], bfhi(v.w) * g1[3]);
            *(GAS v4u*)(C.MIXED + ((size_t)b * SEQ + t0 + row) * 1024 + 512 + 8 * c) = o; }
        __syncthreads();
    }
}
__device__ __forceinline__ void nsa_phase(const Ctx& C, LAS unsigned char* lds, int vcu, int G) {
    constexpr int NU = BATCH * (SEQ / 32);
    if (G == 256) { for (int i = 0; i < 2; ++i) { const int u = i ? (NU - 1 - vcu) : vcu; nsa_unit(C, lds, u >> 8, (u & 255) * 32); } }
    else for (int u = vcu; u < NU; u += G) nsa_unit(C, lds, u >> 8, (u & 255) * 32);
}
}

#ifndef MK_FUSED
#define MK_FUSED 0
#endif
#ifndef MK_SLOW_CMP
#define MK_SLOW_CMP 1
#endif
#ifndef MK_SLOW_NSA
#define MK_SLOW_NSA 1
#endif
constexpr int N_PHASES = 8;
struct Args { const float* in[18]; float* out; unsigned char* ws; int ph_lo, ph_hi; };
__global__ void __launch_bounds__(NWAVES * 64, 2) mega_fwd(Args args) {
    extern __shared__ __attribute__((aligned(16))) unsigned char lds[];
    Frame F;
    F.lds = (LAS unsigned char*)lds;
    F.MISC = (volatile LAS unsigned*)(F.lds + MISC_OFF);
    F.tid = threadIdx.x; F.lane = F.tid & 63; F.wave = __builtin_amdgcn_readfirstlane(F.tid >> 6);
    F.G = gridDim.x; { const int bx = blockIdx.x; F.vcu = (F.G % 8 == 0) ? (bx % 8) * (F.G / 8) + bx / 8 : bx; }
    F.ws = args.ws; F.out = args.out; F.ctl = (gu32*)(args.ws + WS_CTL);
#pragma unroll
    for (int i = 0; i < 18; ++i) F.in[i] = args.in[i];
    for (int u = F.tid; u < (LDS_BYTES - LDSCTL_OFF) / 4; u += NWAVES * 64) ((LAS unsigned*)(F.lds + LDSCTL_OFF))[u] = 0u;
    __syncthreads();
    XcdBarrier bar; bar.bar = (unsigned*)(F.ctl + CW_BAR); bar.x = 0; bar.st = nullptr;
    const int lo = args.ph_lo, hi = args.ph_hi;
    if (hi - lo > 1) bar = xcd_barrier_post((unsigned*)(F.ctl + CW_BAR), F.MISC + 8);
#define IN(k) (lo <= (k) && (k) < hi)
#define BOTH(k) (IN(k) && IN((k) + 1))
#define GRID_BAR() xcd_barrier(bar)
    unsigned char* ws = args.ws;
    pg8::bf16_t* XN = (pg8::bf16_t*)(ws + WS_XN);
    const int gw = F.vcu * NWAVES + F.wave, NGW = F.G * NWAVES;

#ifndef MK_P3_ONLY
    if (IN(0)) { p0_prologue(F); if (BOTH(0)) GRID_BAR(); }

    if (IN(1)) {
        pg8::Gemm g{XN, (const pg8::bf16_t*)(ws + WS_WIN), M, NPROJ, DM};
        { pg8::OrderInA S; S.S.init(M, 11 * 256, F.G, (int)blockIdx.x);
          pg8::EpiInProj E{(pg8::bf16_t*)(ws + WS_CB), (pg8::bf16_t*)(ws + WS_U), (pg8::bf16_t*)(ws + WS_Q), (pg8::bf16_t*)(ws + WS_KCVC), (pg8::bf16_t*)(ws + WS_KSKW), (float*)(ws + WS_GATE)};
          pg8::gemm_phase<pg8::EpiInProj, pg8::OrderInA, true, true, false>(F.lds + RING_OFF, g, S, E); }
        { pg8::OrderInB S{F.G, (int)blockIdx.x};
          pg8::EpiVT E{(pg8::bf16_t*)(ws + WS_VST), (pg8::bf16_t*)(ws + WS_VWT)};
          pg8::gemm_phase<pg8::EpiVT, pg8::OrderInB, false, true, true>(F.lds + RING_OFF, g, S, E); }
        if (BOTH(1)) GRID_BAR();
    }

    if (IN(2)) {
#if MK_SLOW_CMP
        for (int m = gw; m < M; m += NGW) conv_token((const bf16*)(ws + WS_CB), (const bf16*)(ws + WS_U), F.in[3], F.in[10], (bf16*)(ws + WS_MIXED), m, F.lane);
#else
        const cmp::Ctx CC{(const bf16*)(ws + WS_KCVC), (const bf16*)(ws + WS_CW1K), (const bf16*)(ws + WS_CW1V), (const bf16*)(ws + WS_CW2K), (const bf16*)(ws + WS_CW2V), (const float*)(ws + WS_C1P),
                          (bf16*)(ws + WS_KCMP), (bf16*)(ws + WS_VCMPT)};
        if (F.G == 256) {
            const int bx = blockIdx.x, idx = (bx >> 4) * 8 + (bx & 7);
            if (((bx >> 3) & 1) == 0) cmp::cmp_unit(CC, F.lds + RING_OFF, idx);
            else for (int m = idx * NWAVES + F.wave; m < M; m += 128 * NWAVES) conv_token((const bf16*)(ws + WS_CB), (const bf16*)(ws + WS_U), F.in[3], F.in[10], (bf16*)(ws + WS_MIXED), m, F.lane);
        } else {
            for (int u = F.vcu; u < 128; u += F.G) cmp::cmp_unit(CC, F.lds + RING_OFF, u);
            for (int m = gw; m < M; m += NGW) conv_token((const bf16*)(ws + WS_CB), (const bf16*)(ws + WS_U), F.in[3], F.in[10], (bf16*)(ws + WS_MIXED), m, F.lane);
        }
#endif
        if (BOTH(2)) GRID_BAR();
    }

#endif
    if (IN(3)) {
#if !MK_SLOW_NSA
        const nsa::Ctx C{(const bf16*)(ws + WS_Q), (const bf16*)(ws + WS_KCMP), (const bf16*)(ws + WS_VCMPT), (const bf16*)(ws + WS_KSKW), (const bf16*)(ws + WS_VST), (const bf16*)(ws + WS_VWT),
                         (const float*)(ws + WS_GATE), F.in[11], (bf16*)(ws + WS_MIXED)};
        nsa::nsa_phase(C, F.lds + RING_OFF, F.vcu, F.G);
#endif
        if (BOTH(3)) GRID_BAR();
    }

#ifndef MK_P3_ONLY
    if (IN(4)) {
        pg8::Gemm g{(const pg8::bf16_t*)(ws + WS_MIXED), (const pg8::bf16_t*)(ws + WS_WOUT), M, DM, DM};
        pg8::StaticOrder S; S.init(M, DM, F.G, (int)blockIdx.x);
        pg8::EpiOutProj E{F.in[0], F.out, XN, (float*)(ws + WS_SSQ1)};
        pg8::gemm_phase<pg8::EpiOutProj, pg8::StaticOrder, false, true, false>(F.lds + RING_OFF, g, S, E);
        if (BOTH(4)) GRID_BAR();
    }

    if (IN(5)) {
        pg8::Gemm g{XN, (const pg8::bf16_t*)(ws + WS_WGU), M, 2 * DFF, DM};
        pg8::StaticOrder S; S.init(M, 2 * DFF, F.G, (int)blockIdx.x);
        pg8::EpiSwiGLU E{(const float*)(ws + WS_SSQ1), (pg8::bf16_t*)(ws + WS_ACT)};
        pg8::gemm_phase<pg8::EpiSwiGLU, pg8::StaticOrder, true, true, false>(F.lds + RING_OFF, g, S, E);
        if (BOTH(5)) GRID_BAR();
    }

    if (IN(6)) {
        pg8::Gemm g{(const pg8::bf16_t*)(ws + WS_ACT), (const pg8::bf16_t*)(ws + WS_WDN), M, DM, DFF};
        pg8::StaticOrder S; S.init(M, DM, F.G, (int)blockIdx.x);
        pg8::EpiDown E{F.out, (float*)(ws + WS_SSQ2)};
        pg8::gemm_phase<pg8::EpiDown, pg8::StaticOrder, false, true, false>(F.lds + RING_OFF, g, S, E);
        if (BOTH(6)) GRID_BAR();
    }

    if (IN(7)) {
        for (int m = gw; m < M; m += NGW) final_row(F.out, (const float*)(ws + WS_SSQ2), F.in[17], F.out, m, F.lane);
    }
#endif
#undef IN
#undef BOTH
#undef GRID_BAR
}

extern "C" void kernel_launch(void* const* d_in, const int* in_sizes, int n_in, void* d_out, int out_size, void* d_ws, size_t ws_size, hipStream_t stream) {
    static int grid = 0;
    if (grid == 0) {
        if (n_in != 18 || in_sizes[0] != M * DM || out_size != M * DM || ws_size < WS_END) { fprintf(stderr, "kernel_launch: unexpected shapes (n_in %d, in0 %d, out %d, ws %zu); nothing launched\n", n_in, n_in > 0 ? in_sizes[0] : -1, out_size, ws_size); grid = -1; return; }
        int dev = 0, cus = 0, per_cu = 0;
        if (hipGetDevice(&dev) != hipSuccess || hipDeviceGetAttribute(&cus, hipDeviceAttributeMultiprocessorCount, dev) != hipSuccess) { grid = -1; return; }
        if (hipFuncSetAttribute((const void*)mega_fwd, hipFuncAttributeMaxDynamicSharedMemorySize, LDS_BYTES) != hipSuccess) { fprintf(stderr, "kernel_launch: hipFuncSetAttribute failed\n"); grid = -1; return; }
        if (hipOccupancyMaxActiveBlocksPerMultiprocessor(&per_cu, (const void*)mega_fwd, NWAVES * 64, LDS_BYTES) != hipSuccess || per_cu < 1)
            fprintf(stderr, "kernel_launch: note: occupancy query reports %d workgroups per CU\n", per_cu);
        (void)hipGetLastError();
        grid = cus;
    }
    if (grid < 0) return;
    unsigned char* ws = (unsigned char*)d_ws;
    if (hipMemsetAsync(ws + WS_CTL, 0, CTL_ZERO_BYTES, stream) != hipSuccess) { fprintf(stderr, "kernel_launch: memset failed\n"); return; }
    Args a{};
    for (int i = 0; i < 18; ++i) a.in[i] = (const float*)d_in[i];
    a.out = (float*)d_out; a.ws = ws;
#define LAUNCH(lo_, hi_) do { a.ph_lo = (lo_); a.ph_hi = (hi_); hipLaunchKernelGGL(mega_fwd, dim3(grid), dim3(NWAVES * 64), LDS_BYTES, stream, a); } while (0)
#if MK_FUSED
    LAUNCH(0, N_PHASES);
#else
    LAUNCH(0, 1); LAUNCH(1, 2); LAUNCH(2, 3);
#if MK_SLOW_CMP
    {
        const int R = BATCH * NCMP * NKV;
        float* ACMP = (float*)(ws + WS_ACMP); float* HID = (float*)(ws + WS_HID); float* COUT = (float*)(ws + WS_COUT);
        for (int kv = 0; kv < 2; ++kv) {
            slow::cmp_gather_k<<<(unsigned)(((size_t)R * CMPK + 255) / 256), 256, 0, stream>>>((const bf16*)(ws + WS_KCVC), kv ? 128 : 0, (const float*)d_in[kv ? 7 : 4], ACMP);
            slow::gemm_f32<1><<<dim3(CMPH / 64, (R + 63) / 64), 256, 0, stream>>>(ACMP, CMPK, (const float*)d_in[kv ? 8 : 5], CMPH, HID, CMPH, R, CMPH, CMPK);
            slow::gemm_f32<0><<<dim3(1, (R + 63) / 64), 256, 0, stream>>>(HID, CMPH, (const float*)d_in[kv ? 9 : 6], HD, COUT, HD, R, HD, CMPH);
            slow::cmp_pack_k<<<(BATCH * NKV * NCP * HD + 255) / 256, 256, 0, stream>>>(COUT, kv, (bf16*)(ws + (kv ? WS_VCMPT : WS_KCMP)));
        }
    }
#endif
#if MK_SLOW_NSA
    slow::nsa_k<<<M * NKV, 256, 0, stream>>>((const bf16*)(ws + WS_Q), (const bf16*)(ws + WS_KCMP), (const bf16*)(ws + WS_VCMPT), (const bf16*)(ws + WS_KSKW), (const bf16*)(ws + WS_VST), (const bf16*)(ws + WS_VWT),
                                            (const float*)(ws + WS_GATE), (float*)(ws + WS_NSAOUT));
    slow::rms_bf16_k<<<M / 4, 256, 0, stream>>>((const float*)(ws + WS_NSAOUT), (const float*)d_in[11], (bf16*)(ws + WS_MIXED));
#else
    LAUNCH(3, 4);
#endif
    LAUNCH(4, 5); LAUNCH(5, 6); LAUNCH(6, 7); LAUNCH(7, 8);
#endif
    const hipError_t le = hipPeekAtLastError();
    if (le != hipSuccess) fprintf(stderr, "kernel_launch: launch failed: %s\n", hipGetErrorName(le));
}
```

Baseline: 804.6 us.

## Defer late weight transposes, fuse compress bias, and tune NSA accumulators

The output, FFN gate/up and down weight transposes move out of the prologue and into the compress/conv phase, where they overlap with other work. The compression first-layer position bias is now computed inside the MFMA loop from an LDS copy, which removes the precomputed C1P pass. The weight-transpose loader is vectorised and RMS-norm processes two rows at a time. In NSA, the mask check becomes a template parameter, the exp sums are split into four accumulators, and the output accumulator is spilled to LDS across the select branch to save registers. These changes add LDS pressure and move work between phases, which could unbalance the schedule.

```diff
diff --git a/kernel.hip b/kernel.hip
--- a/kernel.hip
+++ b/kernel.hip
@@ -450,14 +450,23 @@
 }
 
 __device__ __forceinline__ void p0_item(const float* W, int N, int k0, int n0, int nvalid, const float* gk, bf16* WT, int ldw, int drow0, LAS float* scr, int lane) {
-#pragma unroll 8
-    for (int i = 0; i < 32; ++i) { const int kk = 2 * i + (lane >> 5), n = lane & 31;
-        float v = (n < nvalid) ? W[(size_t)(k0 + kk) * N + n0 + n] : 0.f; if (gk) v *= gk[k0 + kk]; scr[kk * 33 + n] = v; }
+    const int n4 = (lane & 7) * 4, kq = lane >> 3;
+    f32x4 v[8];
+#pragma unroll
+    for (int i = 0; i < 8; ++i) v[i] = (n4 < nvalid) ? *(const GAS f32x4*)(W + (size_t)(k0 + kq + 8 * i) * N + n0 + n4) : (f32x4){0.f, 0.f, 0.f, 0.f};
+    if (gk) {
+#pragma unroll
+        for (int i = 0; i < 8; ++i) v[i] = v[i] * gk[k0 + kq + 8 * i];
+    }
+#pragma unroll
+    for (int i = 0; i < 8; ++i)
+#pragma unroll
+        for (int e = 0; e < 4; ++e) scr[(n4 + e) * 68 + kq + 8 * i] = v[i][e];
     LDS_WAIT(); asm volatile("" ::: "memory");
     const int c = lane & 7;
 #pragma unroll
-    for (int j = 0; j < 4; ++j) { const int n = (lane >> 3) + 8 * j; const LAS float* s = scr + (8 * c) * 33 + n;
-        v4u o; o.x = pk2(s[0 * 33], s[1 * 33]); o.y = pk2(s[2 * 33], s[3 * 33]); o.z = pk2(s[4 * 33], s[5 * 33]); o.w = pk2(s[6 * 33], s[7 * 33]);
+    for (int j = 0; j < 4; ++j) { const int n = (lane >> 3) + 8 * j; const f32x4 a = *(const LAS f32x4*)(scr + n * 68 + 8 * c), bq = *(const LAS f32x4*)(scr + n * 68 + 8 * c + 4);
+        v4u o; o.x = pk2(a[0], a[1]); o.y = pk2(a[2], a[3]); o.z = pk2(bq[0], bq[1]); o.w = pk2(bq[2], bq[3]);
         *(GAS v4u*)(WT + (size_t)(drow0 + n) * ldw + k0 + 8 * c) = o; }
     LDS_WAIT(); asm volatile("" ::: "memory");
 }
@@ -470,6 +479,22 @@
     if (n0 < SC_VW) return n0 - 128;
     return n0;
 }
+__device__ __forceinline__ void rms_row2_to_bf16(const float* x, const float* g, bf16* xn, int m0, int m1, int lane) {
+    const GAS f32x4* x0 = (const GAS f32x4*)(x + (size_t)m0 * DM) + lane; const GAS f32x4* x1 = (const GAS f32x4*)(x + (size_t)m1 * DM) + lane; const GAS f32x4* gr = (const GAS f32x4*)g + lane;
+    f32x4 v[4], w[4]; float s = 0.f, q = 0.f;
+#pragma unroll
+    for (int j = 0; j < 4; ++j) { v[j] = x0[64 * j]; w[j] = x1[64 * j]; }
+#pragma unroll
+    for (int j = 0; j < 4; ++j) { s += (v[j].x * v[j].x + v[j].y * v[j].y) + (v[j].z * v[j].z + v[j].w * v[j].w); q += (w[j].x * w[j].x + w[j].y * w[j].y) + (w[j].z * w[j].z + w[j].w * w[j].w); }
+#pragma unroll
+    for (int o = 1; o < 64; o <<= 1) { s += __shfl_xor(s, o); q += __shfl_xor(q, o); }
+    const float r0 = 1.0f / sqrtf(s * (1.0f / 1024.0f) + EPS), r1 = 1.0f / sqrtf(q * (1.0f / 1024.0f) + EPS);
+    GAS unsigned long long* o0 = (GAS unsigned long long*)(xn + (size_t)m0 * DM) + lane; GAS unsigned long long* o1 = (GAS unsigned long long*)(xn + (size_t)m1 * DM) + lane;
+#pragma unroll
+    for (int j = 0; j < 4; ++j) { const f32x4 gv = gr[64 * j];
+        o0[64 * j] = (unsigned long long)pk2(v[j].x * r0 * gv.x, v[j].y * r0 * gv.y) | ((unsigned long long)pk2(v[j].z * r0 * gv.z, v[j].w * r0 * gv.w) << 32);
+        o1[64 * j] = (unsigned long long)pk2(w[j].x * r1 * gv.x, w[j].y * r1 * gv.y) | ((unsigned long long)pk2(w[j].z * r1 * gv.z, w[j].w * r1 * gv.w) << 32); }
+}
 __device__ __forceinline__ void rms_row_to_bf16(const float* xrow, const float* g, bf16* orow, int lane) {
     const GAS f32x4* xr = (const GAS f32x4*)xrow + lane; const GAS f32x4* gr = (const GAS f32x4*)g + lane;
     f32x4 v[4]; float s = 0.f;
@@ -484,27 +509,32 @@
 __device__ __forceinline__ void p0_prologue(Frame& F) {
     LAS float* scr = (LAS float*)(F.lds + RING_OFF + F.wave * 16384);
     const int gw = F.vcu * NWAVES + F.wave, NGW = F.G * NWAVES;
-    bf16* WIN_T = (bf16*)(F.ws + WS_WIN); bf16* WOUT_T = (bf16*)(F.ws + WS_WOUT); bf16* WGU_T = (bf16*)(F.ws + WS_WGU); bf16* WDN_T = (bf16*)(F.ws + WS_WDN);
-    constexpr int I_IN = 16 * 89, I_OUT = 16 * 32, I_G = 16 * 88, I_U = 16 * 88, I_DN = 44 * 32, I_C1 = 32 * 8, I_C2 = 4 * 2, I_Z = 448, I_P = 128;
-    constexpr int NITEMS = I_IN + I_OUT + I_G + I_U + I_DN + 2 * I_C1 + 2 * I_C2 + I_Z + I_P;
+    bf16* WIN_T = (bf16*)(F.ws + WS_WIN);
+    constexpr int I_IN = 16 * 89, I_C1 = 32 * 8, I_C2 = 4 * 2, I_Z = 448;
+    constexpr int NITEMS = I_IN + 2 * I_C1 + 2 * I_C2 + I_Z;
     for (int it = gw; it < NITEMS; it += NGW) {
         int r = it;
         if (r < I_IN) { const int kb = r / 89, nb = r % 89, n0 = 32 * nb; p0_item(F.in[2], DIN, 64 * kb, n0, min(32, DIN - n0), nullptr, WIN_T, 1024, win_dst_row(n0), scr, F.lane); continue; } r -= I_IN;
-        if (r < I_OUT) { const int kb = r / 32, nb = r % 32; p0_item(F.in[12], 1024, 64 * kb, 32 * nb, 32, nullptr, WOUT_T, 1024, 32 * nb, scr, F.lane); continue; } r -= I_OUT;
-        if (r < I_G) { const int kb = r / 88, nb = r % 88, n0 = 32 * nb; p0_item(F.in[14], DFF, 64 * kb, n0, 32, F.in[13], WGU_T, 1024, 256 * (n0 >> 7) + (n0 & 127), scr, F.lane); continue; } r -= I_G;
-        if (r < I_U) { const int kb = r / 88, nb = r % 88, n0 = 32 * nb; p0_item(F.in[15], DFF, 64 * kb, n0, 32, F.in[13], WGU_T, 1024, 256 * (n0 >> 7) + 128 + (n0 & 127), scr, F.lane); continue; } r -= I_U;
-        if (r < I_DN) { const int kb = r / 32, nb = r % 32; p0_item(F.in[16], 1024, 64 * kb, 32 * nb, 32, nullptr, WDN_T, DFF, 32 * nb, scr, F.lane); continue; } r -= I_DN;
         if (r < I_C1) { const int kb = r / 8, nb = r % 8; p0_item(F.in[5], CMPH, 64 * kb, 32 * nb, 32, nullptr, (bf16*)(F.ws + WS_CW1K), CMPK, 32 * nb, scr, F.lane); continue; } r -= I_C1;
         if (r < I_C1) { const int kb = r / 8, nb = r % 8; p0_item(F.in[8], CMPH, 64 * kb, 32 * nb, 32, nullptr, (bf16*)(F.ws + WS_CW1V), CMPK, 32 * nb, scr, F.lane); continue; } r -= I_C1;
         if (r < I_C2) { const int kb = r / 2, nb = r % 2; p0_item(F.in[6], HD, 64 * kb, 32 * nb, 32, nullptr, (bf16*)(F.ws + WS_CW2K), CMPH, 32 * nb, scr, F.lane); continue; } r -= I_C2;
         if (r < I_C2) { const int kb = r / 2, nb = r % 2; p0_item(F.in[9], HD, 64 * kb, 32 * nb, 32, nullptr, (bf16*)(F.ws + WS_CW2V), CMPH, 32 * nb, scr, F.lane); continue; } r -= I_C2;
-        if (r < I_Z) { GAS v4u* z = (GAS v4u*)(WIN_T + (size_t)2848 * 1024) + (size_t)r * 64 + F.lane; *z = (v4u){0u, 0u, 0u, 0u}; continue; } r -= I_Z;
-        { const int kv = r >> 6, ch = (r >> 2) & 15, cg = r & 3, col = 64 * cg + F.lane; const float* pos = F.in[kv ? 7 : 4]; const float* w1 = F.in[kv ? 8 : 5]; float a = 0.f;
-#pragma unroll 16
-          for (int k = 128 * ch; k < 128 * ch + 128; ++k) a = fmaf(pos[k], w1[(size_t)k * CMPH + col], a);
-          ((float*)(F.ws + WS_C1P))[(kv * 16 + ch) * 256 + col] = a; }
-    }
-    for (int m = gw; m < M; m += NGW) rms_row_to_bf16(F.in[0] + (size_t)m * DM, F.in[1], (bf16*)(F.ws + WS_XN) + (size_t)m * DM, F.lane);
+        { GAS v4u* z = (GAS v4u*)(WIN_T + (size_t)2848 * 1024) + (size_t)r * 64 + F.lane; *z = (v4u){0u, 0u, 0u, 0u}; }
+    }
+    for (int m = gw; m < M; m += 2 * NGW) rms_row2_to_bf16(F.in[0], F.in[1], (bf16*)(F.ws + WS_XN), m, m + NGW, F.lane);
+}
+__device__ __forceinline__ void late_weights(Frame& F, int w, int nw) {
+    LAS float* scr = (LAS float*)(F.lds + RING_OFF + F.wave * 16384);
+    bf16* WOUT_T = (bf16*)(F.ws + WS_WOUT); bf16* WGU_T = (bf16*)(F.ws + WS_WGU); bf16* WDN_T = (bf16*)(F.ws + WS_WDN);
+    constexpr int I_OUT = 16 * 32, I_G = 16 * 88, I_U = 16 * 88, I_DN = 44 * 32;
+    constexpr int NITEMS = I_OUT + I_G + I_U + I_DN;
+    for (int it = w; it < NITEMS; it += nw) {
+        int r = it;
+        if (r < I_OUT) { const int kb = r / 32, nb = r % 32; p0_item(F.in[12], 1024, 64 * kb, 32 * nb, 32, nullptr, WOUT_T, 1024, 32 * nb, scr, F.lane); continue; } r -= I_OUT;
+        if (r < I_G) { const int kb = r / 88, nb = r % 88, n0 = 32 * nb; p0_item(F.in[14], DFF, 64 * kb, n0, 32, F.in[13], WGU_T, 1024, 256 * (n0 >> 7) + (n0 & 127), scr, F.lane); continue; } r -= I_G;
+        if (r < I_U) { const int kb = r / 88, nb = r % 88, n0 = 32 * nb; p0_item(F.in[15], DFF, 64 * kb, n0, 32, F.in[13], WGU_T, 1024, 256 * (n0 >> 7) + 128 + (n0 & 127), scr, F.lane); continue; } r -= I_U;
+        { const int kb = r / 32, nb = r % 32; p0_item(F.in[16], 1024, 64 * kb, 32 * nb, 32, nullptr, WDN_T, DFF, 32 * nb, scr, F.lane); }
+    }
 }
 
 __device__ __forceinline__ void conv_token(const bf16* CB, const bf16* U, const float* cw, const float* gn, bf16* MIXED, int m, int lane) {
@@ -736,9 +766,10 @@
 
 namespace cmp {
 using f32x16 = __attribute__((ext_vector_type(16))) float;
-constexpr int L_X = 0, X_ROWS = 544, L_G = X_ROWS * 128, G_LD = 528  , L_END = L_G + 32 * G_LD;
+typedef __bf16 bf16x2_t __attribute__((ext_vector_type(2)));
+constexpr int L_X = 0, X_ROWS = 544, L_G = X_ROWS * 128, G_LD = 528  , L_POS = L_G + 32 * G_LD  , L_END = L_POS + 4096;
 static_assert(L_END <= RING_BYTES, "cmp LDS map");
-struct Ctx { const bf16* KCVC; const bf16 *W1K, *W1V, *W2K, *W2V; const float* C1P; bf16* KCMP; bf16* VCMPT; };
+struct Ctx { const bf16* KCVC; const bf16 *W1K, *W1V, *W2K, *W2V; const float *POSK, *POSV; bf16* KCMP; bf16* VCMPT; };
 __device__ __forceinline__ float gelu_tanh(float v) {
     const float u = 0.7978845608028654f * (v + 0.044715f * v * v * v);
     return v * __builtin_amdgcn_rcpf(1.0f + __builtin_amdgcn_exp2f(-2.0f * LOG2E * u));
@@ -749,8 +780,9 @@
     { const bf16* src = C.KCVC + ((size_t)b * SEQ + 16 * n0) * 256 + kv * 128 + g * 64;
       for (int q = tid; q < 528 * 8; q += 512) { const int tok = q >> 3, c8 = q & 7; const v4u v = *(const GAS v4u*)(src + (size_t)tok * 256 + c8 * 8);
           const int rho = (tok & 15) * 34 + (tok >> 4); *(LAS v4u*)(lds + L_X + rho * 128 + ((c8 ^ ((rho >> 1) & 7)) << 4)) = v; } }
-    __syncthreads();
-    f32x16 acc;
+    { const float* pos = kv ? C.POSV : C.POSK; for (int q = tid; q < 1024; q += 512) { const float2 pv = *(const float2*)(pos + 2 * q); *(LAS unsigned*)(lds + L_POS + 4 * q) = pk2(pv.x, pv.y); } }
+    __syncthreads();
+    f32x16 acc; float c1p = 0.f;
 #pragma unroll
     for (int i = 0; i < 16; ++i) acc[i] = 0.f;
     const bf16* wrow = (kv ? C.W1V : C.W1K) + (size_t)(32 * wave + r32) * CMPK + 8 * hi;
@@ -762,11 +794,12 @@
             const bf16x8 a = *(const LAS bf16x8*)(xr + (((2 * dq + hi) ^ swz) << 4));
             const bf16x8 bw = *(const GAS bf16x8*)(wrow + l * 64 + dq * 16);
             acc = __builtin_amdgcn_mfma_f32_32x32x16_bf16(a, bw, acc, 0, 0, 0);
-        }
-    }
-    { const int col = 32 * wave + r32; float c1 = 0.f;
-#pragma unroll
-      for (int j = 0; j < 16; ++j) c1 += C.C1P[(kv * 16 + j) * 256 + col];
+            const v4u pz = *(const LAS v4u*)(lds + L_POS + (l * 64 + dq * 16 + 8 * hi) * 2); const v4u bz = __builtin_bit_cast(v4u, bw);
+#pragma unroll
+            for (int j = 0; j < 4; ++j) c1p = fmaf(bflo(bz[j]), bflo(pz[j]), fmaf(bfhi(bz[j]), bfhi(pz[j]), c1p));
+        }
+    }
+    { const int col = 32 * wave + r32; float c1; { auto rr = __builtin_amdgcn_permlane32_swap(__float_as_uint(c1p), __float_as_uint(c1p), false, false); c1 = __uint_as_float(rr[0]) + __uint_as_float(rr[1]); }
 #pragma unroll
       for (int i = 0; i < 16; ++i) { const int n = (i & 3) + 8 * (i >> 2) + 4 * hi; *(LAS bf16*)(lds + L_G + n * G_LD + col * 2) = (bf16)f2bf(gelu_tanh(acc[i] + c1)); } }
     __syncthreads();
@@ -801,9 +834,9 @@
 using f32x16 = __attribute__((ext_vector_type(16))) float;
 typedef float f32x2_t __attribute__((ext_vector_type(2))); typedef __bf16 bf16x2_t __attribute__((ext_vector_type(2)));
 __device__ __forceinline__ unsigned cvtpk(float lo, float hi) { f32x2_t v = {lo, hi}; bf16x2_t b = __builtin_convertvector(v, bf16x2_t); return __builtin_bit_cast(unsigned, b); }
-constexpr int L_KV = 0, L_IMP = 65536, IMP_LD = 132, L_SELM = L_IMP + 64 * IMP_LD * 4, L_UNION = L_SELM + 1024, L_SSQ = L_UNION + 64, L_END = L_SSQ + 128;
+constexpr int L_KV = 0, L_IMP = 65536, IMP_LD = 132, L_OT = 65536  , L_SELM = 131072 + 1024, L_UNION = L_SELM + 1024, L_SSQ = L_UNION + 64, L_END = L_SSQ + 128;
 constexpr int OUTS_LD = 520;
-static_assert(L_END <= RING_BYTES && 32 * OUTS_LD * 2 <= 65536, "nsa LDS map");
+static_assert(L_END <= LDS_BYTES && L_IMP + 64 * IMP_LD * 4 <= L_OT + 65536 && L_OT + 65536 <= 131072 && 32 * OUTS_LD * 2 <= 65536, "nsa LDS map");
 
 __device__ __forceinline__ float half_max(float m) { auto rr = __builtin_amdgcn_permlane32_swap(__float_as_uint(m), __float_as_uint(m), false, false); return fmaxf(__uint_as_float(rr[0]), __uint_as_float(rr[1])); }
 __device__ __forceinline__ float half_sum(float m) { auto rr = __builtin_amdgcn_permlane32_swap(__float_as_uint(m), __float_as_uint(m), false, false); return __uint_as_float(rr[0]) + __uint_as_float(rr[1]); }
@@ -815,8 +848,8 @@
         if (HASV) __builtin_amdgcn_global_load_lds((const GAS unsigned*)(v + (size_t)row * vs + c8 * 8), (LAS unsigned*)(kb + 8192 + (16 * wg + 8 * i) * 128), 16, 0, 0); }
 }
 
-template <bool DO_PV, bool DO_IMP>
-__device__ __forceinline__ void step32(LAS const unsigned char* kb, int kt, const bf16x8 (&qf)[4], const int (&off)[4], float sl, float b0, int klo, int rng, bool need_mask,
+template <bool DO_PV, bool DO_IMP, bool MASK>
+__device__ __forceinline__ void step32(LAS const unsigned char* kb, int kt, const bf16x8 (&qf)[4], const int (&off)[4], float sl, float b0, int klo, int rng,
                                        float& m, float& l, f32x16 (&O)[2], int hi, LAS float* improw, int jb, float invl, bool impw) {
     f32x16 p;
 #pragma unroll
@@ -829,7 +862,7 @@
     for (int i = 0; i < 16; ++i) {
         const int c = (i & 3) + 8 * (i >> 2) + 32 * kt;
         float a = fmaf(sl, (float)c, p[i]);
-        if (need_mask) { if ((unsigned)(c + 4 * hi - klo) > (unsigned)rng) a = NEG; }
+        if (MASK) { if ((unsigned)(c + 4 * hi - klo) > (unsigned)rng) a = NEG; }
         p[i] = a; rm = fmaxf(rm, a);
     }
     const float sl4 = sl * (float)(4 * hi);
@@ -845,10 +878,11 @@
         m = mn;
     }
     const float mb = m - b0 - sl4;
-    float ps = 0.f;
-#pragma unroll
-    for (int i = 0; i < 16; ++i) { p[i] = __builtin_amdgcn_exp2f(p[i] - mb); ps += p[i]; }
-    l += ps;
+    float ps0 = 0.f, ps1 = 0.f, ps2 = 0.f, ps3 = 0.f;
+#pragma unroll
+    for (int i = 0; i < 16; i += 4) { p[i] = __builtin_amdgcn_exp2f(p[i] - mb); p[i + 1] = __builtin_amdgcn_exp2f(p[i + 1] - mb); p[i + 2] = __builtin_amdgcn_exp2f(p[i + 2] - mb); p[i + 3] = __builtin_amdgcn_exp2f(p[i + 3] - mb);
+        ps0 += p[i]; ps1 += p[i + 1]; ps2 += p[i + 2]; ps3 += p[i + 3]; }
+    l += (ps0 + ps1) + (ps2 + ps3);
     if (DO_IMP) {
 #pragma unroll
         for (int gq = 0; gq < 4; ++gq) {
@@ -902,8 +936,7 @@
     if (tid < 32) SSQ[tid] = 0.f;
     if (tid < 8) UNI[tid] = 0u;
     f32x16 OT[2];
-#pragma unroll
-    for (int i = 0; i < 16; ++i) { OT[0][i] = 0.f; OT[1][i] = 0.f; }
+    LAS float* otl = (LAS float*)(lds + L_OT) + tid;
     const int pair = g * 32 + tq;
     LAS float* improw = IMP + pair * IMP_LD;
 
@@ -932,14 +965,18 @@
                 int rng = khi - klo; if (rng < 0) { klo = 1 << 20; rng = 0; }                                                                        \
                 const bool skip = (MODE == MODE_SEL) && !__any(klo == 0);                                                                            \
                 if (!skip) { const bool nm = __any(klo > 0 || rng < 63); LAS const unsigned char* kb_ = kv + (it_ & 1) * 16384;                      \
-                    step32<HASV, MODE == MODE_CMP2>(kb_, 0, qf, off, sl, b0, klo, rng, nm, m_, l_, O, hi, improw, 16 * x, invl_c, hq == 0); \
-                    step32<HASV, MODE == MODE_CMP2>(kb_, 1, qf, off, sl, b0, klo, rng, nm, m_, l_, O, hi, improw, 16 * x, invl_c, hq == 0); } } \
+                    if (nm) { step32<HASV, MODE == MODE_CMP2, true>(kb_, 0, qf, off, sl, b0, klo, rng, m_, l_, O, hi, improw, 16 * x, invl_c, hq == 0);     \
+                              step32<HASV, MODE == MODE_CMP2, true>(kb_, 1, qf, off, sl, b0, klo, rng, m_, l_, O, hi, improw, 16 * x, invl_c, hq == 0); }   \
+                    else    { step32<HASV, MODE == MODE_CMP2, false>(kb_, 0, qf, off, sl, b0, klo, rng, m_, l_, O, hi, improw, 16 * x, invl_c, hq == 0);    \
+                              step32<HASV, MODE == MODE_CMP2, false>(kb_, 1, qf, off, sl, b0, klo, rng, m_, l_, O, hi, improw, 16 * x, invl_c, hq == 0); } } } \
             asm volatile("s_waitcnt vmcnt(0)" ::: "memory"); __syncthreads();                                                                        \
         }                                                                                                                                            \
         const float lt = half_sum(l_);                                                                                                               \
         if (MODE == MODE_CMP1) { m_c = m_; invl_c = lt > 0.f ? 1.0f / lt : 0.f; }                                                                    \
         else { const float sc = (lt > 0.f) ? (GATEV) / lt : 0.f;                                                                                     \
-            _Pragma("unroll") for (int i = 0; i < 16; ++i) { OT[0][i] += sc * O[0][i]; OT[1][i] += sc * O[1][i]; } }                                 \
+            if (MODE == MODE_CMP2) { _Pragma("unroll") for (int i = 0; i < 16; ++i) { OT[0][i] = sc * O[0][i]; OT[1][i] = sc * O[1][i]; } }           \
+            else if (MODE == MODE_SEL) { _Pragma("unroll") for (int i = 0; i < 16; ++i) { otl[i * 512] += sc * O[0][i]; otl[(16 + i) * 512] += sc * O[1][i]; } } \
+            else { _Pragma("unroll") for (int i = 0; i < 16; ++i) { OT[0][i] = otl[i * 512] + sc * O[0][i]; OT[1][i] = otl[(16 + i) * 512] + sc * O[1][i]; } } } \
     }
 
 #define CMP_MASK sl = 16.0f * slope2; b0 = slope2 * (float)(1024 * x + 31 - t); klo = 0; khi = min(63, nlim - 64 * x);
@@ -969,6 +1006,8 @@
         (void)__hip_atomic_fetch_or(UNI + (pr >> 5) * 4 + (sub >> 1), sm << (16 * (sub & 1)), __ATOMIC_RELAXED, __HIP_MEMORY_SCOPE_WORKGROUP);
     }
     __syncthreads();
+#pragma unroll
+    for (int i = 0; i < 16; ++i) { otl[i * 512] = OT[0][i]; otl[(16 + i) * 512] = OT[1][i]; }
     {
 #pragma unroll
         for (int w = 0; w < 4; ++w) selw[w] = SELM[pair * 4 + w];
@@ -991,6 +1030,9 @@
     {
         const int nwin = min(9, jcur + 1);
 #define WIN_MASK sl = slope2; b0 = slope2 * (float)(64 * x - t); klo = max(0, t - 511 - 64 * x); khi = min(63, t - 64 * x);
+#ifdef NSA_XWIN
+        NSA_BRANCH(MODE_SEL, nwin, nxt_ = jcur - ni_, kwb + (size_t)x * 64 * 256, 256, vwb + (size_t)x * 4096, 64, WIN_MASK, 0.f)
+#endif
         NSA_BRANCH(MODE_WIN, nwin, nxt_ = jcur - ni_, kwb + (size_t)x * 64 * 256, 256, vwb + (size_t)x * 4096, 64, WIN_MASK, gate[2])
 #undef WIN_MASK
     }
@@ -1033,6 +1075,9 @@
 #endif
 #ifndef MK_SLOW_NSA
 #define MK_SLOW_NSA 1
+#endif
+#ifndef MK_REP
+#define MK_REP -1
 #endif
 constexpr int N_PHASES = 8;
 struct Args { const float* in[18]; float* out; unsigned char* ws; int ph_lo, ph_hi; };
@@ -1074,15 +1119,18 @@
 
     if (IN(2)) {
 #if MK_SLOW_CMP
+        late_weights(F, gw, NGW);
         for (int m = gw; m < M; m += NGW) conv_token((const bf16*)(ws + WS_CB), (const bf16*)(ws + WS_U), F.in[3], F.in[10], (bf16*)(ws + WS_MIXED), m, F.lane);
 #else
-        const cmp::Ctx CC{(const bf16*)(ws + WS_KCVC), (const bf16*)(ws + WS_CW1K), (const bf16*)(ws + WS_CW1V), (const bf16*)(ws + WS_CW2K), (const bf16*)(ws + WS_CW2V), (const float*)(ws + WS_C1P),
+        const cmp::Ctx CC{(const bf16*)(ws + WS_KCVC), (const bf16*)(ws + WS_CW1K), (const bf16*)(ws + WS_CW1V), (const bf16*)(ws + WS_CW2K), (const bf16*)(ws + WS_CW2V), F.in[4], F.in[7],
                           (bf16*)(ws + WS_KCMP), (bf16*)(ws + WS_VCMPT)};
         if (F.G == 256) {
             const int bx = blockIdx.x, idx = (bx >> 4) * 8 + (bx & 7);
             if (((bx >> 3) & 1) == 0) cmp::cmp_unit(CC, F.lds + RING_OFF, idx);
-            else for (int m = idx * NWAVES + F.wave; m < M; m += 128 * NWAVES) conv_token((const bf16*)(ws + WS_CB), (const bf16*)(ws + WS_U), F.in[3], F.in[10], (bf16*)(ws + WS_MIXED), m, F.lane);
+            else { late_weights(F, idx * NWAVES + F.wave, 128 * NWAVES);
+                for (int m = idx * NWAVES + F.wave; m < M; m += 128 * NWAVES) conv_token((const bf16*)(ws + WS_CB), (const bf16*)(ws + WS_U), F.in[3], F.in[10], (bf16*)(ws + WS_MIXED), m, F.lane); }
         } else {
+            late_weights(F, gw, NGW); __syncthreads();
             for (int u = F.vcu; u < 128; u += F.G) cmp::cmp_unit(CC, F.lds + RING_OFF, u);
             for (int m = gw; m < M; m += NGW) conv_token((const bf16*)(ws + WS_CB), (const bf16*)(ws + WS_U), F.in[3], F.in[10], (bf16*)(ws + WS_MIXED), m, F.lane);
         }
@@ -1178,6 +1226,9 @@
 #endif
     LAUNCH(4, 5); LAUNCH(5, 6); LAUNCH(6, 7); LAUNCH(7, 8);
 #endif
+#ifdef MK_EXTRA_LO
+    LAUNCH(MK_EXTRA_LO, MK_EXTRA_HI);
+#endif
     const hipError_t le = hipPeekAtLastError();
     if (le != hipSuccess) fprintf(stderr, "kernel_launch: launch failed: %s\n", hipGetErrorName(le));
 }
```

After: 738.0 us. -8.3%, faster.
